# Kernel tuning notes

Hardware: AMD Instinct MI355X
Metric: run time of the kernel (lower is better)

Reference implementation:

```python
"""Hybrid diffusion / flow-matching backbone layer stack over latent tokens.

Inputs:
  x      (BATCH, SEQ, D_MODEL)     noisy latent tokens (flattened GRID_W-wide grid)
  c      (BATCH, D_MODEL)          per-sample conditioning vector
  ctx    (BATCH, CTX_LEN, D_MODEL) context tokens (un-noised prefix, no grid)
  c_ctx  (D_MODEL,)                learned constant conditioning for context tokens
  + per-layer parameters stacked along a leading DEPTH axis.
Output:
  (BATCH, SEQ, D_MODEL) latent stream after DEPTH layers and a final RMSNorm.

Each layer: adaLN-modulated RMSNorm -> ONE combined input projection whose columns
feed two parallel token mixers (bidirectional S5 diagonal SSM with GLU, and
differential attention with 2-D axial rotary) plus two per-channel branch gates;
each branch is projected to D_MODEL, merged by sigmoid gates, then one output
projection and a gated residual; then an adaLN-modulated SwiGLU FFN sub-layer.
Context tokens share all weights, use c_ctx for modulation and read only context.
"""
import math
import jax, jax.numpy as jnp
from jax import lax

D_MODEL = 2048
BATCH = 16
SEQ = 2048
DEPTH = 1

GRID_W = 64
CTX_LEN = 256
D_SSM = 1024
GROUP_CH = 16
SSM_GROUPS = D_SSM // GROUP_CH
SSM_STATE = 64
N_DIR = 2
DT_MIN = 1e-3
DT_MAX = 1e-1
N_HEADS = 8
HEAD_DIM = 64
V_DIM = 2 * HEAD_DIM
D_QK = N_HEADS * 2 * HEAD_DIM
D_ATTN = N_HEADS * V_DIM
ATTN_SCALE = HEAD_DIM ** -0.5
ROPE_AXIS_DIM = HEAD_DIM // 2
ROPE_BASE = 10000.0
Q_BLOCK = 128
D_FF = ((8 * D_MODEL + 3 * 256 - 1) // (3 * 256)) * 256
D_IN = D_SSM + 2 * D_QK + D_ATTN + 2 * D_MODEL
IN_SPLITS = (D_SSM, D_SSM + D_QK, D_SSM + 2 * D_QK, D_SSM + 2 * D_QK + D_ATTN,
             D_SSM + 2 * D_QK + D_ATTN + D_MODEL)
EPS = 1e-6


def rms_norm(x, g):
    xf = x.astype(jnp.float32)
    y = xf * lax.rsqrt(jnp.mean(xf * xf, axis=-1, keepdims=True) + EPS)
    return (y * g.astype(jnp.float32)).astype(x.dtype)


def modulate(h, shift, scale):
    return h * (1.0 + scale) + shift


def axial_rope_tables(rows):
    """cos/sin tables for 2-D axial rotary; each (rows*GRID_W, 1, 1, ROPE_AXIS_DIM//2)."""
    row = jnp.repeat(jnp.arange(rows, dtype=jnp.float32), GRID_W)
    col = jnp.tile(jnp.arange(GRID_W, dtype=jnp.float32), rows)
    inv = 1.0 / (ROPE_BASE ** (jnp.arange(0, ROPE_AXIS_DIM, 2, dtype=jnp.float32) / ROPE_AXIS_DIM))
    ang_r = (row[:, None] * inv)[:, None, None, :]
    ang_c = (col[:, None] * inv)[:, None, None, :]
    return jnp.cos(ang_r), jnp.sin(ang_r), jnp.cos(ang_c), jnp.sin(ang_c)


def rope_half(x, cos, sin):
    x1, x2 = jnp.split(x, 2, axis=-1)
    return jnp.concatenate([x1 * cos - x2 * sin, x2 * cos + x1 * sin], axis=-1)


def apply_axial_rope(x, tables):
    cos_r, sin_r, cos_c, sin_c = tables
    xr, xc = jnp.split(x.astype(jnp.float32), 2, axis=-1)
    out = jnp.concatenate([rope_half(xr, cos_r, sin_r), rope_half(xc, cos_c, sin_c)], axis=-1)
    return out.astype(x.dtype)


def s5_discretise(a_re, a_im, log_dt, b_re, b_im):
    """Zero-order hold: lam_bar = exp(lam*dt), B_bar = (lam_bar - 1)/lam * B."""
    lam = lax.complex(a_re.astype(jnp.float32), a_im.astype(jnp.float32))
    dt = jnp.exp(log_dt.astype(jnp.float32))[:, None]
    lam_bar = jnp.exp(lam * dt)
    b = lax.complex(b_re.astype(jnp.float32), b_im.astype(jnp.float32))
    b_bar = ((lam_bar - 1.0) / lam)[..., None] * b
    return lam_bar, b_bar


def linear_scan(lam_bar, bu):
    """h_t = lam_bar * h_{t-1} + bu_t, h_{-1} = 0; bu (B, L, G, P) complex."""
    a = jnp.broadcast_to(lam_bar, (1, bu.shape[1]) + lam_bar.shape)

    def combine(e1, e2):
        a1, b1 = e1
        a2, b2 = e2
        return a2 * a1, a2 * b1 + b2

    _, states = lax.associative_scan(combine, (a, bu), axis=1)
    return states


def s5_glu(y, w_glu, b_glu, dtype):
    z = jax.nn.gelu(y)
    return (z * jax.nn.sigmoid(z @ w_glu + b_glu)).astype(dtype)


def s5_branch(u_c, u_l, a_re, a_im, log_dt, b_re, b_im, c_re, c_im, d_skip, w_glu, b_glu, with_ctx):
    """Bidirectional S5 over context prefix and latent tokens.
    u_c (B, Lc, D_SSM), u_l (B, L, D_SSM). Latent scans start from the final
    context state of the same direction. Returns (y_ctx or None, y_lat)."""
    bsz, lc, _ = u_c.shape
    n_lat = u_l.shape[1]
    uc = u_c.astype(jnp.float32).reshape(bsz, lc, SSM_GROUPS, GROUP_CH)
    ul = u_l.astype(jnp.float32).reshape(bsz, n_lat, SSM_GROUPS, GROUP_CH)
    ys_c, ys_l = [], []
    for direction in range(N_DIR):
        rev = direction == 1
        lam_bar, b_bar = s5_discretise(a_re[direction], a_im[direction], log_dt[direction],
                                       b_re[direction], b_im[direction])
        c_mat = lax.complex(c_re[direction].astype(jnp.float32), c_im[direction].astype(jnp.float32))
        uc_d = jnp.flip(uc, axis=1) if rev else uc
        ul_d = jnp.flip(ul, axis=1) if rev else ul
        bu_c = jnp.einsum('blgc,gpc->blgp', uc_d.astype(jnp.complex64), b_bar)
        st_c = linear_scan(lam_bar, bu_c)
        bu_l = jnp.einsum('blgc,gpc->blgp', ul_d.astype(jnp.complex64), b_bar)
        bu_l = bu_l.at[:, 0].add(lam_bar * st_c[:, -1])
        st_l = linear_scan(lam_bar, bu_l)
        yl = jnp.real(jnp.einsum('blgp,gcp->blgc', st_l, c_mat))
        ys_l.append(jnp.flip(yl, axis=1) if rev else yl)
        if with_ctx:
            yc = jnp.real(jnp.einsum('blgp,gcp->blgc', st_c, c_mat))
            ys_c.append(jnp.flip(yc, axis=1) if rev else yc)
    d = d_skip.astype(jnp.float32).reshape(SSM_GROUPS, GROUP_CH)
    y_l = (ys_l[0] + ys_l[1] + d * ul).reshape(bsz, n_lat, D_SSM)
    y_l = s5_glu(y_l, w_glu, b_glu, u_l.dtype)
    y_c = None
    if with_ctx:
        y_c = (ys_c[0] + ys_c[1] + d * uc).reshape(bsz, lc, D_SSM)
        y_c = s5_glu(y_c, w_glu, b_glu, u_c.dtype)
    return y_c, y_l


def diff_attention(q, k, v, lam):
    """q (B,Lq,H,2,d), k (B,Lk,H,2,d), v (B,Lk,H,E) -> (B,Lq,H,E); (softmax1 - lam*softmax2) V."""
    s = jnp.einsum('bqhmd,bkhmd->bhmqk', q, k).astype(jnp.float32) * ATTN_SCALE
    p = jax.nn.softmax(s, axis=-1)
    p = p[:, :, 0] - lam * p[:, :, 1]
    return jnp.einsum('bhqk,bkhe->bqhe', p.astype(v.dtype), v)


def blocked_diff_attention(q, k, v, lam):
    """Sweep Q_BLOCK-query blocks over all keys (latent + context)."""
    bsz, n_lat, heads = q.shape[:3]
    nb = n_lat // Q_BLOCK
    qb = jnp.moveaxis(q.reshape(bsz, nb, Q_BLOCK, heads, 2, HEAD_DIM), 1, 0)
    ob = lax.map(lambda blk: diff_attention(blk, k, v, lam), qb)
    return jnp.moveaxis(ob, 0, 1).reshape(bsz, n_lat, heads, V_DIM)


def head_out(o, g, lam_init):
    return (rms_norm(o, g) * (1.0 - lam_init)).reshape(o.shape[0], o.shape[1], D_ATTN)


def branch_merge(y_ssm, o_attn, g_s, g_a, w_ps, w_pa, w_o):
    merged = jax.nn.sigmoid(g_s) * (y_ssm @ w_ps) + jax.nn.sigmoid(g_a) * (o_attn @ w_pa)
    return merged @ w_o


def swiglu(h, w_in, w_out):
    gate, up = jnp.split(h @ w_in, 2, axis=-1)
    return (jax.nn.silu(gate) * up) @ w_out


def setup_inputs(seed: int = 0) -> dict:
    key = jax.random.key(seed)
    ks = jax.random.split(key, 32)
    f32 = jnp.float32

    def nrm(k, shape, s):
        return jax.random.normal(k, shape, f32) * s

    ssm_shape = (DEPTH, N_DIR, SSM_GROUPS, SSM_STATE)
    return {
        "x": nrm(ks[0], (BATCH, SEQ, D_MODEL), 1.0),
        "c": nrm(ks[1], (BATCH, D_MODEL), 1.0),
        "ctx": nrm(ks[2], (BATCH, CTX_LEN, D_MODEL), 1.0),
        "c_ctx": nrm(ks[3], (D_MODEL,), 1.0),
        "w_ada": nrm(ks[4], (DEPTH, D_MODEL, 6 * D_MODEL), 0.5 * D_MODEL ** -0.5),
        "b_ada": nrm(ks[5], (DEPTH, 6 * D_MODEL), 0.02),
        "norm1_g": 1.0 + nrm(ks[6], (DEPTH, D_MODEL), 0.02),
        "w_in": nrm(ks[7], (DEPTH, D_MODEL, D_IN), D_MODEL ** -0.5),
        "ssm_a_re": -0.5 + nrm(ks[8], ssm_shape, 0.01),
        "ssm_a_im": jnp.pi * jnp.arange(SSM_STATE, dtype=f32) + nrm(ks[9], ssm_shape, 0.01),
        "ssm_log_dt": jax.random.uniform(ks[10], (DEPTH, N_DIR, SSM_GROUPS), f32,
                                         math.log(DT_MIN), math.log(DT_MAX)),
        "ssm_b_re": nrm(ks[11], ssm_shape + (GROUP_CH,), (2 * GROUP_CH) ** -0.5),
        "ssm_b_im": nrm(ks[12], ssm_shape + (GROUP_CH,), (2 * GROUP_CH) ** -0.5),
        "ssm_c_re": nrm(ks[13], (DEPTH, N_DIR, SSM_GROUPS, GROUP_CH, SSM_STATE), (2 * SSM_STATE) ** -0.5),
        "ssm_c_im": nrm(ks[14], (DEPTH, N_DIR, SSM_GROUPS, GROUP_CH, SSM_STATE), (2 * SSM_STATE) ** -0.5),
        "ssm_d": nrm(ks[15], (DEPTH, D_SSM), 1.0),
        "w_glu": nrm(ks[16], (DEPTH, D_SSM, D_SSM), D_SSM ** -0.5),
        "b_glu": nrm(ks[17], (DEPTH, D_SSM), 0.02),
        "lambda_q1": nrm(ks[18], (DEPTH, HEAD_DIM), 0.1),
        "lambda_k1": nrm(ks[19], (DEPTH, HEAD_DIM), 0.1),
        "lambda_q2": nrm(ks[20], (DEPTH, HEAD_DIM), 0.1),
        "lambda_k2": nrm(ks[21], (DEPTH, HEAD_DIM), 0.1),
        "subln_g": 1.0 + nrm(ks[22], (DEPTH, V_DIM), 0.02),
        "w_proj_ssm": nrm(ks[23], (DEPTH, D_SSM, D_MODEL), D_SSM ** -0.5),
        "w_proj_attn": nrm(ks[24], (DEPTH, D_ATTN, D_MODEL), D_ATTN ** -0.5),
        "w_out": nrm(ks[25], (DEPTH, D_MODEL, D_MODEL), D_MODEL ** -0.5),
        "norm2_g": 1.0 + nrm(ks[26], (DEPTH, D_MODEL), 0.02),
        "w_ffn_in": nrm(ks[27], (DEPTH, D_MODEL, 2 * D_FF), D_MODEL ** -0.5),
        "w_ffn_out": nrm(ks[28], (DEPTH, D_FF, D_MODEL), D_FF ** -0.5),
        "norm_f_g": 1.0 + nrm(ks[29], (D_MODEL,), 0.02),
    }


def reference(x, c, ctx, c_ctx, w_ada, b_ada, norm1_g, w_in, ssm_a_re, ssm_a_im, ssm_log_dt,
              ssm_b_re, ssm_b_im, ssm_c_re, ssm_c_im, ssm_d, w_glu, b_glu,
              lambda_q1, lambda_k1, lambda_q2, lambda_k2, subln_g,
              w_proj_ssm, w_proj_attn, w_out, norm2_g, w_ffn_in, w_ffn_out, norm_f_g):
    bsz, n_lat, _ = x.shape
    n_ctx = ctx.shape[1]
    rows = n_lat // GRID_W
    rope = axial_rope_tables(rows)
    silu_c = jax.nn.silu(c)
    silu_cc = jax.nn.silu(c_ctx)

    for li in range(DEPTH):
        with_ctx = li < DEPTH - 1
        lam_init = 0.8 - 0.6 * math.exp(-0.3 * li)
        mod = silu_c @ w_ada[li] + b_ada[li]
        mod_c = silu_cc @ w_ada[li] + b_ada[li]
        sh1, sc1, g1, sh2, sc2, g2 = jnp.split(mod[:, None, :], 6, axis=-1)
        sh1c, sc1c, g1c, sh2c, sc2c, g2c = jnp.split(mod_c, 6, axis=-1)

        h = modulate(rms_norm(x, norm1_g[li]), sh1, sc1)
        hc = modulate(rms_norm(ctx, norm1_g[li]), sh1c, sc1c)
        u, q, k, v, g_s, g_a = jnp.split(h @ w_in[li], IN_SPLITS, axis=-1)
        uc, qc, kc, vc, g_sc, g_ac = jnp.split(hc @ w_in[li], IN_SPLITS, axis=-1)

        y_ssm_c, y_ssm = s5_branch(uc, u, ssm_a_re[li], ssm_a_im[li], ssm_log_dt[li],
                                   ssm_b_re[li], ssm_b_im[li], ssm_c_re[li], ssm_c_im[li],
                                   ssm_d[li], w_glu[li], b_glu[li], with_ctx)

        lq1 = lambda_q1[li].astype(jnp.float32)
        lk1 = lambda_k1[li].astype(jnp.float32)
        lq2 = lambda_q2[li].astype(jnp.float32)
        lk2 = lambda_k2[li].astype(jnp.float32)
        lam = jnp.exp(jnp.sum(lq1 * lk1)) - jnp.exp(jnp.sum(lq2 * lk2)) + lam_init
        q = apply_axial_rope(q.reshape(bsz, n_lat, N_HEADS, 2, HEAD_DIM), rope)
        k = apply_axial_rope(k.reshape(bsz, n_lat, N_HEADS, 2, HEAD_DIM), rope)
        v = v.reshape(bsz, n_lat, N_HEADS, V_DIM)
        kc = kc.reshape(bsz, n_ctx, N_HEADS, 2, HEAD_DIM)
        vc = vc.reshape(bsz, n_ctx, N_HEADS, V_DIM)
        k_all = jnp.concatenate([k, kc], axis=1)
        v_all = jnp.concatenate([v, vc], axis=1)
        o = head_out(blocked_diff_attention(q, k_all, v_all, lam), subln_g[li], lam_init)

        x_mid = x + g1 * branch_merge(y_ssm, o, g_s, g_a, w_proj_ssm[li], w_proj_attn[li], w_out[li])

        if with_ctx:
            oc = diff_attention(qc.reshape(bsz, n_ctx, N_HEADS, 2, HEAD_DIM), kc, vc, lam)
            oc = head_out(oc, subln_g[li], lam_init)
            ctx = ctx + g1c * branch_merge(y_ssm_c, oc, g_sc, g_ac, w_proj_ssm[li],
                                           w_proj_attn[li], w_out[li])
            ctx = ctx + g2c * swiglu(modulate(rms_norm(ctx, norm2_g[li]), sh2c, sc2c),
                                     w_ffn_in[li], w_ffn_out[li])

        x = x_mid + g2 * swiglu(modulate(rms_norm(x_mid, norm2_g[li]), sh2, sc2),
                                w_ffn_in[li], w_ffn_out[li])

    return rms_norm(x, norm_f_g)
```

## Files before the change

kernel.hip:

```cpp
#include <hip/hip_runtime.h>
#include <hip/hip_cooperative_groups.h>
#include <cstdio>
#include <cstdint>
namespace cg = cooperative_groups;

#define LAS __attribute__((address_space(3)))
#define DI __device__ __forceinline__
typedef unsigned short bf16_t;
typedef short bf16x8 __attribute__((ext_vector_type(8)));
typedef float f32x4 __attribute__((ext_vector_type(4)));
typedef float f32x16 __attribute__((ext_vector_type(16)));
typedef unsigned u32x4 __attribute__((ext_vector_type(4)));
typedef unsigned u32x2 __attribute__((ext_vector_type(2)));
typedef float f32x2_t __attribute__((ext_vector_type(2)));
typedef __bf16 bf16x2_t __attribute__((ext_vector_type(2)));

constexpr int DM = 2048, NB = 16, SEQ = 2048, LCTX = 256, MLAT = NB * SEQ, MCTX = NB * LCTX, MTOT = MLAT + MCTX;
constexpr int KVLEN = SEQ + LCTX;
constexpr int DFF = 5632, DIN = 8192, NMOD = 6 * DM;
constexpr int TCH = 32;
constexpr int UROWS_PAD = 1280, UK = 768;
constexpr float QSCALE = 0.125f * 1.4426950408889634f;
constexpr int NTHREADS = 512;
constexpr int LDS_BYTES = 147456;

constexpr size_t MiB = 1u << 20;
constexpr size_t WS_WIN = 0, WS_WGLU = 32 * MiB, WS_WPS = 34 * MiB, WS_WPA = 38 * MiB, WS_WOUT = 42 * MiB, WS_WFI = 50 * MiB, WS_WFO = 94 * MiB;
constexpr size_t WS_BT3 = 116 * MiB, WS_BT1 = 164 * MiB, WS_MOD = 180 * MiB, WS_ROPE = 181 * MiB, WS_LAMS = 181 * MiB + 16384, WS_LAMT = 181 * MiB + 32768;
constexpr size_t WS_H = 182 * MiB, WS_OATT = 182 * MiB, WS_YSSM = 246 * MiB, WS_H2 = 182 * MiB;
constexpr size_t WS_UG = 326 * MiB, WS_S = 446 * MiB, WS_VT = 526 * MiB, WS_TMP = 326 * MiB, WS_HID = 326 * MiB;
constexpr size_t WS_Q = 598 * MiB, WS_Z = 598 * MiB, WS_K = 662 * MiB, WS_MERGED = 598 * MiB;
constexpr size_t WS_SGS = 734 * MiB, WS_SGA = 862 * MiB, WS_CGU = 990 * MiB, WS_ROWSS = 991 * MiB, WS_END = 992 * MiB;

DI unsigned pk2(float lo, float hi) { f32x2_t v = {lo, hi}; bf16x2_t b = __builtin_convertvector(v, bf16x2_t); return __builtin_bit_cast(unsigned, b); }
DI u32x2 pk4(f32x4 v) { u32x2 r; r.x = pk2(v[0], v[1]); r.y = pk2(v[2], v[3]); return r; }
DI float bf2f(unsigned h) { return __uint_as_float(h << 16); }
DI f32x4 unpk4(u32x2 w) { f32x4 r; r[0] = bf2f(w.x & 0xffffu); r[1] = bf2f(w.x >> 16); r[2] = bf2f(w.y & 0xffffu); r[3] = bf2f(w.y >> 16); return r; }
DI bf16_t f2bf1(float f) { return (bf16_t)(pk2(f, 0.f) & 0xffffu); }
DI float sigmoidf_(float x) { return __builtin_amdgcn_rcpf(1.f + __expf(-x)); }
DI float wave_sum(float v) {
#pragma unroll
    for (int o = 1; o < 64; o <<= 1) v += __shfl_xor(v, o);
    return v;
}

namespace pg8 {
constexpr int BM = 256, BK = 64, HALF = 128, HTB = HALF * BK * 2, STAGE_BYTES = 8 * HTB, NXCD = 8, WGM = 8;
__host__ __device__ __forceinline__ int lds_byte(int r, int c) { const int st = (r >> 4) * 2 + (c >> 5), rr = r & 15, cc = c & 31, ob = rr * 64 + cc * 2; return st * 1024 + (ob ^ (((ob >> 9) & 1) << 5)); }
__host__ __device__ __forceinline__ int perm32(int rho) { const int n = rho >> 4, i = rho & 15; return 8 * (i >> 2) + 4 * n + (i & 3); }
__host__ __device__ __forceinline__ void stage_rc(int b, int& R, int& C) { const int st = b / 1024, sb = b % 1024, swz = sb ^ (((sb >> 9) & 1) << 5); R = (st >> 1) * 16 + swz / 64; C = (st & 1) * 32 + (swz % 64) / 2; }

struct Unit { int pm, pn, bz; };
struct Gemm { const bf16_t* A; const bf16_t* Bt; int lda, ldb, K; size_t sA, sB; };

struct StaticOrder {
    int nM, nN, nB, nwg, G, c;
    DI void init(int nM_, int nN_, int nB_, int G_, int c_) { nM = nM_; nN = nN_; nB = nB_; nwg = nM_ * nN_; G = G_; c = c_; }
    DI bool next(int i, Unit& u) const {
        const int tot = nwg * nB; const long L = (long)i * G + c; if (L >= tot) return false;
        int wg = (int)L; { const int q = tot / NXCD, r = tot % NXCD, xcd = wg % NXCD, off = wg / NXCD; wg = (xcd < r ? xcd * (q + 1) : r * (q + 1) + (xcd - r) * q) + off; }
        u.bz = wg / nwg; const int wgid = wg % nwg;
        const int nig = WGM * nN, gid = wgid / nig, fm = gid * WGM, gsz = (nM - fm) < WGM ? (nM - fm) : WGM;
        u.pm = fm + ((wgid % nig) % gsz); u.pn = (wgid % nig) / gsz; return true;
    }
};
struct CtxOrder {
    int G, c;
    DI bool next(int i, Unit& u) const {
        const int L = i * G + c; if (L >= 16 * 12) return false;
        u.bz = 0; u.pm = 128 + L / 12; const int j = L % 12; u.pn = j < 4 ? j : j + 4; return true;
    }
};

template <class Epi, class Sched>
DI void gemm_phase(LAS unsigned char* lds, const Gemm g, const Sched& S, const Epi& E) {
    const int tid = threadIdx.x, wid = __builtin_amdgcn_readfirstlane(tid >> 6), lane = tid & 63, wr = wid >> 2, wc = wid & 3, fr = lane & 15, fq = lane >> 4;
    const int K = g.K, nt = K / BK;
    unsigned voffA[2], voffB[2];
#pragma unroll
    for (int i = 0; i < 2; ++i) { int R, C; stage_rc(tid * 16 + i * 8192, R, C); const int Rb = (R & ~31) + perm32(R & 31); voffA[i] = (unsigned)(R * g.lda + C) * 2u; voffB[i] = (unsigned)(Rb * g.ldb + C) * 2u; }
    const size_t kstep = (size_t)(BK * 2);
    const size_t hsA = (size_t)HALF * g.lda * 2, hsB = (size_t)HALF * g.ldb * 2;
    const unsigned ldsw = (unsigned)wid * 1024u;
    const int aoff = lds_byte(wr * 64 + fr, fq * 8), boff = lds_byte(wc * 32 + fr, fq * 8);
#define PG8_SA(b, h) (((b) * 2 + (h)) * HTB)
#define PG8_SB(b, h) ((4 + (b) * 2 + (h)) * HTB)
#define PG8_STAGE(bufoff, gbase, voff) do { _Pragma("unroll") for (int _i = 0; _i < 2; ++_i) \
        __builtin_amdgcn_global_load_lds((const unsigned*)((const char*)(gbase) + (voff)[_i]), (LAS unsigned*)(lds + (bufoff) + ldsw + _i * 8192), 16, 0, 0); } while (0)
#define PG8_LDA(dst, b, h) do { _Pragma("unroll") for (int m = 0; m < 4; ++m) _Pragma("unroll") for (int k = 0; k < 2; ++k) dst[m][k] = *(const LAS bf16x8*)(lds + PG8_SA(b, h) + aoff + m * 2048 + k * 1024); } while (0)
#define PG8_LDB(dst, b, h) do { _Pragma("unroll") for (int n = 0; n < 2; ++n) _Pragma("unroll") for (int k = 0; k < 2; ++k) dst[n][k] = *(const LAS bf16x8*)(lds + PG8_SB(b, h) + boff + n * 2048 + k * 1024); } while (0)
#define PG8_MMA(ai, bj, At, Bt) do { __builtin_amdgcn_s_setprio(1); _Pragma("unroll") for (int m = 0; m < 4; ++m) _Pragma("unroll") for (int n = 0; n < 2; ++n) _Pragma("unroll") for (int k = 0; k < 2; ++k) \
        acc[ai][bj][m][n] = __builtin_amdgcn_mfma_f32_16x16x32_bf16(Bt[n][k], At[m][k], acc[ai][bj][m][n], 0, 0, 0); __builtin_amdgcn_s_setprio(0); } while (0)
#define PG8_WAIT_V(n) asm volatile("s_waitcnt vmcnt(" #n ")" ::: "memory")
#define PG8_WAIT_L(n) asm volatile("s_waitcnt lgkmcnt(" #n ")" ::: "memory")
#define PG8_BAR __builtin_amdgcn_s_barrier()
#define PG8_SCHED __builtin_amdgcn_sched_barrier(0)
#define PG8_UA(u) ((const char*)g.A + ((size_t)(u).bz * g.sA + (size_t)(u).pm * BM * g.lda) * 2)
#define PG8_UB(u) ((const char*)g.Bt + ((size_t)(u).bz * g.sB + (size_t)(u).pn * BM * g.ldb) * 2)
    Unit cur, nxt; int ui = 0;
    if (!S.next(0, cur)) return;
    f32x4 acc[2][2][4][2];
#pragma unroll
    for (int a = 0; a < 2; ++a)
#pragma unroll
        for (int b = 0; b < 2; ++b)
#pragma unroll
            for (int m = 0; m < 4; ++m)
#pragma unroll
                for (int n = 0; n < 2; ++n) acc[a][b][m][n] = (f32x4){0.f, 0.f, 0.f, 0.f};
    bf16x8 At[4][2], B0[2][2], B1[2][2];
    const char* cA = PG8_UA(cur); const char* cB = PG8_UB(cur);
    PG8_STAGE(PG8_SB(0, 0), cB, voffB); PG8_STAGE(PG8_SB(0, 1), cB + hsB, voffB); PG8_STAGE(PG8_SA(0, 0), cA, voffA); PG8_STAGE(PG8_SA(0, 1), cA + hsA, voffA);
    if (wr == 1) PG8_BAR;
    PG8_WAIT_V(2); PG8_BAR;
    PG8_STAGE(PG8_SB(1, 0), cB + kstep, voffB); PG8_STAGE(PG8_SA(1, 0), cA + kstep, voffA); PG8_STAGE(PG8_SB(1, 1), cB + hsB + kstep, voffB);
    PG8_WAIT_V(6); PG8_BAR;
    for (;;) {
        const bool has_next = S.next(ui + 1, nxt);
        const char* nA = has_next ? PG8_UA(nxt) : cA; const char* nB = has_next ? PG8_UB(nxt) : cB;
        for (int t = 0; t < nt; t += 2) {
            const bool last = (t == nt - 2);
            const char* a1 = cA + (size_t)(t + 1) * kstep;
            const char* a2 = last ? nA : cA + (size_t)(t + 2) * kstep; const char* b2 = last ? nB : cB + (size_t)(t + 2) * kstep;
            const char* a3 = a2 + kstep; const char* b3 = b2 + kstep;
            PG8_LDB(B0, 0, 0); PG8_LDB(B1, 0, 1); PG8_SCHED; PG8_LDA(At, 0, 0); PG8_STAGE(PG8_SA(1, 1), a1 + hsA, voffA);
            PG8_WAIT_V(8); PG8_WAIT_L(0); PG8_BAR; PG8_MMA(0, 0, At, B0); PG8_MMA(0, 1, At, B1); PG8_BAR; PG8_SCHED;
            PG8_LDA(At, 0, 1); PG8_STAGE(PG8_SB(0, 0), b2, voffB); PG8_STAGE(PG8_SB(0, 1), b2 + hsB, voffB); PG8_STAGE(PG8_SA(0, 0), a2, voffA);
            PG8_WAIT_V(8); PG8_WAIT_L(0); PG8_BAR; PG8_MMA(1, 0, At, B0); PG8_MMA(1, 1, At, B1); PG8_BAR; PG8_SCHED;
            PG8_LDB(B0, 1, 0); PG8_LDB(B1, 1, 1); PG8_SCHED; PG8_LDA(At, 1, 0); PG8_STAGE(PG8_SA(0, 1), a2 + hsA, voffA);
            PG8_WAIT_V(8); PG8_WAIT_L(0); PG8_BAR; PG8_MMA(0, 0, At, B0); PG8_MMA(0, 1, At, B1); PG8_BAR; PG8_SCHED;
            PG8_LDA(At, 1, 1); PG8_STAGE(PG8_SB(1, 0), b3, voffB); PG8_STAGE(PG8_SB(1, 1), b3 + hsB, voffB); PG8_STAGE(PG8_SA(1, 0), a3, voffA);
            PG8_WAIT_V(8); PG8_WAIT_L(0); PG8_BAR; PG8_MMA(1, 0, At, B0); PG8_MMA(1, 1, At, B1); PG8_BAR; PG8_SCHED;
        }
        if (wr == 0) PG8_BAR;
        E(acc, cur, wr, wc, fr, fq);
        if (!has_next) break;
#pragma unroll
        for (int a = 0; a < 2; ++a)
#pragma unroll
            for (int b = 0; b < 2; ++b)
#pragma unroll
                for (int m = 0; m < 4; ++m)
#pragma unroll
                    for (int n = 0; n < 2; ++n) acc[a][b][m][n] = (f32x4){0.f, 0.f, 0.f, 0.f};
        cur = nxt; cA = nA; cB = nB; ++ui;
        if (wr == 1) PG8_BAR;
    }
    PG8_WAIT_V(0);
    PG8_BAR;
#undef PG8_SA
#undef PG8_SB
#undef PG8_STAGE
#undef PG8_LDA
#undef PG8_LDB
#undef PG8_MMA
#undef PG8_WAIT_V
#undef PG8_WAIT_L
#undef PG8_BAR
#undef PG8_SCHED
#undef PG8_UA
#undef PG8_UB
}

#define EPI_ARGS const f32x4 (&acc)[2][2][4][2], const Unit& u, int wr, int wc, int fr, int fq
#define EPI_ROWS _Pragma("unroll") for (int ai = 0; ai < 2; ++ai) _Pragma("unroll") for (int m = 0; m < 4; ++m)
#define EPI_BJ _Pragma("unroll") for (int bj = 0; bj < 2; ++bj)
DI u32x4 pk8(const f32x4 a, const f32x4 b) { u32x4 r; r.x = pk2(a[0], a[1]); r.y = pk2(a[2], a[3]); r.z = pk2(b[0], b[1]); r.w = pk2(b[2], b[3]); return r; }
DI void unpk8(const u32x4 w, f32x4& a, f32x4& b) { a[0] = bf2f(w.x & 0xffffu); a[1] = bf2f(w.x >> 16); a[2] = bf2f(w.y & 0xffffu); a[3] = bf2f(w.y >> 16); b[0] = bf2f(w.z & 0xffffu); b[1] = bf2f(w.z >> 16); b[2] = bf2f(w.w & 0xffffu); b[3] = bf2f(w.w >> 16); }
DI f32x4 sig4(const f32x4 v) { f32x4 s; s[0] = sigmoidf_(v[0]); s[1] = sigmoidf_(v[1]); s[2] = sigmoidf_(v[2]); s[3] = sigmoidf_(v[3]); return s; }

struct EpiInProj {
    bf16_t *Ug, *Q, *Kb, *Vt, *SGs, *SGa; const float* rope;
    DI void operator()(EPI_ARGS) const {
        const int pn = u.pn; const int rbase = u.pm * 256 + wr * 64 + fr;
        EPI_ROWS {
            const int r = rbase + ai * 128 + m * 16;
            const bool lat = r < MLAT;
            int b, t; if (lat) { b = r >> 11; t = r & 2047; } else { const int rr = r - MLAT; b = rr >> 8; t = rr & 255; }
            if (pn < 4) {
                EPI_BJ { const int col = pn * 256 + bj * 128 + wc * 32 + fq * 8; const int g = col >> 4, cc = col & 15;
                    bf16_t* p = Ug + (size_t)g * (UROWS_PAD * UK) + (size_t)(r >> 5) * UK + (r & 31) * 16 + cc; *(u32x4*)p = pk8(acc[ai][bj][m][0], acc[ai][bj][m][1]); }
            } else if (pn < 12) {
                const bool isq = pn < 8;
                const int pos = (wc & 1) ? (t & 63) : (t >> 6);
                const f32x4* rp = (const f32x4*)(rope + (pos * 16 + (fq & 1) * 8) * 2);
                f32x4 cs[4];
#pragma unroll
                for (int e = 0; e < 4; ++e) cs[e] = (f32x4){1.f, 0.f, 1.f, 0.f};
                if (lat) {
#pragma unroll
                    for (int e = 0; e < 4; ++e) cs[e] = rp[e];
                }
                const float sgn = (fq & 2) ? 1.f : -1.f;
                bf16_t* dst = isq ? Q + (size_t)r * 1024 : Kb + (size_t)(b * KVLEN + (lat ? t : SEQ + t)) * 1024;
                EPI_BJ {
                    f32x4 o[2];
#pragma unroll
                    for (int n = 0; n < 2; ++n)
#pragma unroll
                        for (int i = 0; i < 4; ++i) { const float v = acc[ai][bj][m][n][i]; const float pv = __shfl_xor(v, 32); const int e = n * 4 + i;
                            const float cc = cs[e >> 1][(e & 1) * 2], ss = cs[e >> 1][(e & 1) * 2 + 1]; o[n][i] = v * cc + sgn * pv * ss; }
                    if (isq) { o[0] = o[0] * QSCALE; o[1] = o[1] * QSCALE; }
                    const int col0 = (pn - (isq ? 4 : 8)) * 256 + bj * 128 + wc * 32 + fq * 8;
                    *(u32x4*)(dst + col0) = pk8(o[0], o[1]);
                }
            } else if (pn < 16) {
                const int kvpos = lat ? t : SEQ + t;
                EPI_BJ { const int colv = (pn - 12) * 256 + bj * 128 + wc * 32 + fq * 8; bf16_t* p = Vt + (size_t)(b * 1024 + colv) * KVLEN + kvpos;
                    const f32x4 v0 = acc[ai][bj][m][0], v1 = acc[ai][bj][m][1];
                    p[0] = f2bf1(v0[0]); p[KVLEN] = f2bf1(v0[1]); p[2 * KVLEN] = f2bf1(v0[2]); p[3 * KVLEN] = f2bf1(v0[3]);
                    p[4 * KVLEN] = f2bf1(v1[0]); p[5 * KVLEN] = f2bf1(v1[1]); p[6 * KVLEN] = f2bf1(v1[2]); p[7 * KVLEN] = f2bf1(v1[3]); }
            } else {
                bf16_t* dst = (pn < 24 ? SGs : SGa) + (size_t)r * 2048 + (pn - (pn < 24 ? 16 : 24)) * 256;
                EPI_BJ { const int col = bj * 128 + wc * 32 + fq * 8; *(u32x4*)(dst + col) = pk8(sig4(acc[ai][bj][m][0]), sig4(acc[ai][bj][m][1])); }
            }
        }
    }
};
struct EpiSsm1 {
    float* S;
    DI void operator()(EPI_ARGS) const {
        EPI_ROWS { const int r = u.pm * 256 + wr * 64 + fr + ai * 128 + m * 16; float* rowp = S + ((size_t)u.bz * UROWS_PAD + r) * 256;
            EPI_BJ { const int col = bj * 128 + wc * 32 + fq * 8; *(f32x4*)(rowp + col) = acc[ai][bj][m][0]; *(f32x4*)(rowp + col + 4) = acc[ai][bj][m][1]; } }
    }
};
DI float gelu_tanh(float y) { const float a = 1.5957691216057308f * (y + 0.044715f * y * y * y); return y * sigmoidf_(a); }
DI f32x4 gelu4(const f32x4 v) { f32x4 z; z[0] = gelu_tanh(v[0]); z[1] = gelu_tanh(v[1]); z[2] = gelu_tanh(v[2]); z[3] = gelu_tanh(v[3]); return z; }
struct EpiSsm3 {
    bf16_t* Z;
    DI void operator()(EPI_ARGS) const {
        EPI_ROWS { const int r = u.pm * 256 + wr * 64 + fr + ai * 128 + m * 16;
            EPI_BJ { const int coln = u.pn * 256 + bj * 128 + wc * 32 + fq * 8; const int t = coln >> 4, c = coln & 15;
                *(u32x4*)(Z + (size_t)(r * TCH + t) * 1024 + u.bz * 16 + c) = pk8(gelu4(acc[ai][bj][m][0]), gelu4(acc[ai][bj][m][1])); } }
    }
};
struct EpiGlu {
    const bf16_t* Z; const float* bglu; bf16_t* Y;
    DI void operator()(EPI_ARGS) const {
        EPI_ROWS { const int r = u.pm * 256 + wr * 64 + fr + ai * 128 + m * 16;
            EPI_BJ { const int col = u.pn * 256 + bj * 128 + wc * 32 + fq * 8; const f32x4 b0 = *(const f32x4*)(bglu + col), b1 = *(const f32x4*)(bglu + col + 4);
                f32x4 z0, z1; unpk8(*(const u32x4*)(Z + (size_t)r * 1024 + col), z0, z1);
                *(u32x4*)(Y + (size_t)r * 1024 + col) = pk8(z0 * sig4(acc[ai][bj][m][0] + b0), z1 * sig4(acc[ai][bj][m][1] + b1)); } }
    }
};
struct EpiProj1 {
    const bf16_t* SG; bf16_t* tmp;
    DI void operator()(EPI_ARGS) const {
        EPI_ROWS { const int r = u.pm * 256 + wr * 64 + fr + ai * 128 + m * 16;
            EPI_BJ { const int col = u.pn * 256 + bj * 128 + wc * 32 + fq * 8; f32x4 s0, s1; unpk8(*(const u32x4*)(SG + (size_t)r * 2048 + col), s0, s1);
                *(u32x4*)(tmp + (size_t)r * 2048 + col) = pk8(s0 * acc[ai][bj][m][0], s1 * acc[ai][bj][m][1]); } }
    }
};
struct EpiProj2 {
    const bf16_t* SG; const bf16_t* tmp; bf16_t* Mg;
    DI void operator()(EPI_ARGS) const {
        EPI_ROWS { const int r = u.pm * 256 + wr * 64 + fr + ai * 128 + m * 16;
            EPI_BJ { const int col = u.pn * 256 + bj * 128 + wc * 32 + fq * 8; f32x4 s0, s1, t0, t1; unpk8(*(const u32x4*)(SG + (size_t)r * 2048 + col), s0, s1);
                unpk8(*(const u32x4*)(tmp + (size_t)r * 2048 + col), t0, t1);
                *(u32x4*)(Mg + (size_t)r * 2048 + col) = pk8(t0 + s0 * acc[ai][bj][m][0], t1 + s1 * acc[ai][bj][m][1]); } }
    }
};
struct EpiResid {
    const float* base; const float* gate; float* out;
    DI void operator()(EPI_ARGS) const {
        EPI_ROWS { const int r = u.pm * 256 + wr * 64 + fr + ai * 128 + m * 16; const float* gp = gate + (size_t)(r >> 11) * NMOD;
            EPI_BJ { const int col = u.pn * 256 + bj * 128 + wc * 32 + fq * 8; const f32x4 g0 = *(const f32x4*)(gp + col), g1 = *(const f32x4*)(gp + col + 4);
                const float* bp = base + (size_t)r * 2048 + col; const f32x4 b0 = *(const f32x4*)(bp), b1 = *(const f32x4*)(bp + 4);
                float* op = out + (size_t)r * 2048 + col; *(f32x4*)(op) = b0 + g0 * acc[ai][bj][m][0]; *(f32x4*)(op + 4) = b1 + g1 * acc[ai][bj][m][1]; } }
    }
};
struct EpiMid {
    const float* x; const float* mod; const float* g2n; float* out; bf16_t* H2; float* rowss;
    DI void operator()(EPI_ARGS) const {
        EPI_ROWS { const int r = u.pm * 256 + wr * 64 + fr + ai * 128 + m * 16; const float* mr = mod + (size_t)(r >> 11) * NMOD; float ssq = 0.f;
            EPI_BJ { const int col = u.pn * 256 + bj * 128 + wc * 32 + fq * 8; const f32x4 g0 = *(const f32x4*)(mr + 2 * DM + col), g1 = *(const f32x4*)(mr + 2 * DM + col + 4);
                const float* bp = x + (size_t)r * 2048 + col; const f32x4 v0 = *(const f32x4*)(bp) + g0 * acc[ai][bj][m][0], v1 = *(const f32x4*)(bp + 4) + g1 * acc[ai][bj][m][1];
                float* op = out + (size_t)r * 2048 + col; *(f32x4*)(op) = v0; *(f32x4*)(op + 4) = v1;
                ssq += (v0[0] * v0[0] + v0[1] * v0[1]) + (v0[2] * v0[2] + v0[3] * v0[3]) + (v1[0] * v1[0] + v1[1] * v1[1]) + (v1[2] * v1[2] + v1[3] * v1[3]);
                const f32x4 n0 = *(const f32x4*)(g2n + col), n1 = *(const f32x4*)(g2n + col + 4), c0 = *(const f32x4*)(mr + 4 * DM + col), c1 = *(const f32x4*)(mr + 4 * DM + col + 4);
                *(u32x4*)(H2 + (size_t)r * 2048 + col) = pk8(v0 * n0 * (c0 + 1.f), v1 * n1 * (c1 + 1.f)); }
            ssq += __shfl_xor(ssq, 16); ssq += __shfl_xor(ssq, 32);
            if (fq == 0) atomicAdd(rowss + r, ssq); }
    }
};
struct EpiFfnIn {
    bf16_t* Hd; const float* rowss; const float* cgu;
    DI void operator()(EPI_ARGS) const {
        const float* cp = cgu + (size_t)((u.pm * 256) >> 11) * (2 * DFF) + u.pn * 256 + wc * 32 + fq * 8;
        const f32x4 cg0 = *(const f32x4*)(cp), cg1 = *(const f32x4*)(cp + 4), cu0 = *(const f32x4*)(cp + 128), cu1 = *(const f32x4*)(cp + 132);
        EPI_ROWS { const int r = u.pm * 256 + wr * 64 + fr + ai * 128 + m * 16;
            const float rstd = rsqrtf(rowss[r] * (1.f / DM) + 1e-6f);
            const int col = u.pn * 128 + wc * 32 + fq * 8;
            const f32x4 g0 = acc[ai][0][m][0] * rstd + cg0, g1 = acc[ai][0][m][1] * rstd + cg1, u0 = acc[ai][1][m][0] * rstd + cu0, u1 = acc[ai][1][m][1] * rstd + cu1;
            *(u32x4*)(Hd + (size_t)r * DFF + col) = pk8(g0 * sig4(g0) * u0, g1 * sig4(g1) * u1); }
    }
};
}

namespace att {
constexpr int KROWB = 272, VROWB = 144, KT_BYTES = 64 * KROWB, VT_BYTES = 128 * VROWB, BUF = KT_BYTES + VT_BYTES, XCH_OFF = 2 * BUF;
#define MFMA32(a, b, c) __builtin_amdgcn_mfma_f32_32x32x16_bf16((a), (b), (c), 0, 0, 0)
DI void attn_phase(LAS unsigned char* lds, const bf16_t* Q, const bf16_t* Kb, const bf16_t* Vt, bf16_t* O, const float* subln, const float* lamp, int G, int cblk) {
    const int tid = threadIdx.x, lane = tid & 63, w = __builtin_amdgcn_readfirstlane(tid >> 6), q32 = lane & 31, hi = lane >> 5;
    const int map = w >> 2;
    const float lam = lamp[0];
    const int krow = (q32 & ~12) | ((q32 & 4) << 1) | ((q32 & 8) >> 1);
    const int kdst = (tid >> 4) * KROWB + (tid & 15) * 16;
    const int vdst = KT_BYTES + (tid >> 3) * VROWB + (tid & 7) * 16;
    const int kfo = krow * KROWB + (map * 64 + hi * 8) * 2;
    const int vfo = KT_BYTES + q32 * VROWB + hi * 16;
    for (int L = cblk; L < NB * 8 * 16; L += G) {
        const int bh = L >> 4, qb = L & 15, b = bh >> 3, h = bh & 7;
        const int qrow = b * SEQ + qb * 128 + (w & 3) * 32 + q32;
        bf16x8 qf[4];
        { const bf16_t* qp = Q + (size_t)qrow * 1024 + h * 128 + map * 64 + hi * 8;
#pragma unroll
          for (int ds = 0; ds < 4; ++ds) qf[ds] = *(const bf16x8*)(qp + ds * 16); }
        const bf16_t* ksrc = Kb + ((size_t)(b * KVLEN) + (tid >> 4)) * 1024 + h * 128 + (tid & 15) * 8;
        const bf16_t* vsrc = Vt + ((size_t)(bh * 128) + (tid >> 3)) * KVLEN + (tid & 7) * 8;
        u32x4 kr0, kr1, vr0, vr1;
        kr0 = *(const u32x4*)(ksrc); kr1 = *(const u32x4*)(ksrc + 32 * 1024); vr0 = *(const u32x4*)(vsrc); vr1 = *(const u32x4*)(vsrc + (size_t)64 * KVLEN);
        *(LAS u32x4*)(lds + kdst) = kr0; *(LAS u32x4*)(lds + kdst + 32 * KROWB) = kr1; *(LAS u32x4*)(lds + vdst) = vr0; *(LAS u32x4*)(lds + vdst + 64 * VROWB) = vr1;
        __syncthreads();
        f32x16 o[4];
#pragma unroll
        for (int db = 0; db < 4; ++db)
#pragma unroll
            for (int r = 0; r < 16; ++r) o[db][r] = 0.f;
        float mrun = -1e30f, lsum = 0.f;
        for (int t = 0; t < KVLEN / 64; ++t) {
            const bool more = (t + 1 < KVLEN / 64);
            if (more) { const bf16_t* kp = ksrc + (size_t)(t + 1) * 64 * 1024; const bf16_t* vp = vsrc + (t + 1) * 64;
                kr0 = *(const u32x4*)(kp); kr1 = *(const u32x4*)(kp + 32 * 1024); vr0 = *(const u32x4*)(vp); vr1 = *(const u32x4*)(vp + (size_t)64 * KVLEN); }
            LAS unsigned char* bufp = lds + (t & 1) * BUF;
            f32x16 st[2];
#pragma unroll
            for (int kb = 0; kb < 2; ++kb) {
#pragma unroll
                for (int r = 0; r < 16; ++r) st[kb][r] = 0.f;
#pragma unroll
                for (int ds = 0; ds < 4; ++ds) { const bf16x8 a = *(const LAS bf16x8*)(bufp + kfo + kb * 32 * KROWB + ds * 32); st[kb] = MFMA32(a, qf[ds], st[kb]); }
            }
            float mx = st[0][0];
#pragma unroll
            for (int r = 1; r < 16; ++r) mx = fmaxf(mx, st[0][r]);
#pragma unroll
            for (int r = 0; r < 16; ++r) mx = fmaxf(mx, st[1][r]);
            mx = fmaxf(mx, __shfl_xor(mx, 32));
            if (__any(mx > mrun + 8.f)) {
                const float mn = fmaxf(mrun, mx); const float al = __builtin_amdgcn_exp2f(mrun - mn); lsum *= al; mrun = mn;
#pragma unroll
                for (int db = 0; db < 4; ++db)
#pragma unroll
                    for (int r = 0; r < 16; ++r) o[db][r] *= al;
            }
            float ps = 0.f;
#pragma unroll
            for (int kb = 0; kb < 2; ++kb)
#pragma unroll
                for (int r = 0; r < 16; ++r) { const float p = __builtin_amdgcn_exp2f(st[kb][r] - mrun); st[kb][r] = p; ps += p; }
            lsum += ps;
#pragma unroll
            for (int kb = 0; kb < 2; ++kb)
#pragma unroll
                for (int s = 0; s < 2; ++s) {
                    u32x4 pw; pw.x = pk2(st[kb][8 * s + 0], st[kb][8 * s + 1]); pw.y = pk2(st[kb][8 * s + 2], st[kb][8 * s + 3]); pw.z = pk2(st[kb][8 * s + 4], st[kb][8 * s + 5]); pw.w = pk2(st[kb][8 * s + 6], st[kb][8 * s + 7]);
                    const bf16x8 pb = __builtin_bit_cast(bf16x8, pw);
#pragma unroll
                    for (int db = 0; db < 4; ++db) { const bf16x8 a = *(const LAS bf16x8*)(bufp + vfo + db * 32 * VROWB + kb * 64 + s * 32); o[db] = MFMA32(a, pb, o[db]); }
                }
            if (more) { LAS unsigned char* nb = lds + ((t + 1) & 1) * BUF;
                *(LAS u32x4*)(nb + kdst) = kr0; *(LAS u32x4*)(nb + kdst + 32 * KROWB) = kr1; *(LAS u32x4*)(nb + vdst) = vr0; *(LAS u32x4*)(nb + vdst + 64 * VROWB) = vr1; }
            __syncthreads();
        }
        lsum += __shfl_xor(lsum, 32);
        const float inv = 1.f / lsum;
        LAS float* xp = (LAS float*)(lds + XCH_OFF) + ((w & 3) * 64) * 64 + lane;
        if (map == 1) {
#pragma unroll
            for (int db = 0; db < 4; ++db)
#pragma unroll
                for (int r = 0; r < 16; ++r) xp[(db * 16 + r) * 64] = o[db][r] * inv;
        }
        __syncthreads();
        if (map == 0) {
            float ss = 0.f;
#pragma unroll
            for (int db = 0; db < 4; ++db)
#pragma unroll
                for (int r = 0; r < 16; ++r) { const float v = o[db][r] * inv - lam * xp[(db * 16 + r) * 64]; o[db][r] = v; ss += v * v; }
            ss += __shfl_xor(ss, 32);
            const float rstd = rsqrtf(ss * (1.f / 128.f) + 1e-6f) * 0.8f;
            bf16_t* op = O + (size_t)qrow * 1024 + h * 128;
#pragma unroll
            for (int db = 0; db < 4; ++db)
#pragma unroll
                for (int r4 = 0; r4 < 4; ++r4) { const int d0 = 32 * db + 8 * r4 + 4 * hi; const f32x4 gv = *(const f32x4*)(subln + d0); f32x4 v;
                    v[0] = o[db][4 * r4 + 0] * rstd * gv[0]; v[1] = o[db][4 * r4 + 1] * rstd * gv[1]; v[2] = o[db][4 * r4 + 2] * rstd * gv[2]; v[3] = o[db][4 * r4 + 3] * rstd * gv[3];
                    *(u32x2*)(op + d0) = pk4(v); }
        }
    }
}
}

struct Args { const float* in[30]; float* out; unsigned char* ws; int ph_lo, ph_hi; };

DI void transpose_item(const float* W, int K, int Nsrc, bf16_t* WT, int dest_n0, int src_n0, int k0, LAS float* scr, int lane) {
#pragma unroll 8
    for (int i = 0; i < 32; ++i) { const int kk = 2 * i + (lane >> 5); scr[kk * 33 + (lane & 31)] = W[(size_t)(k0 + kk) * Nsrc + src_n0 + (lane & 31)]; }
    asm volatile("s_waitcnt lgkmcnt(0)" ::: "memory");
    const int c = lane & 7;
#pragma unroll
    for (int j = 0; j < 4; ++j) { const int n = (lane >> 3) + 8 * j; const LAS float* s = scr + (8 * c) * 33 + n;
        u32x4 o; o.x = pk2(s[0 * 33], s[1 * 33]); o.y = pk2(s[2 * 33], s[3 * 33]); o.z = pk2(s[4 * 33], s[5 * 33]); o.w = pk2(s[6 * 33], s[7 * 33]);
        *(u32x4*)(WT + (size_t)(dest_n0 + n) * K + k0 + 8 * c) = o; }
    asm volatile("s_waitcnt lgkmcnt(0)" ::: "memory");
}

DI void mod_item(LAS unsigned char* lds, const float* cvec, const float* cctx, const float* wada, const float* bada, float* mod, int it) {
    const int tid = threadIdx.x, lane = tid & 63, w = tid >> 6;
    LAS float* sl = (LAS float*)lds + w * (17 * 256);
    for (int idx = lane; idx < 17 * 256; idx += 64) { const int r = idx >> 8, kk = idx & 255; const float cv = (r < 16) ? cvec[r * DM + 256 * w + kk] : cctx[256 * w + kk]; sl[idx] = cv * sigmoidf_(cv); }
    asm volatile("s_waitcnt lgkmcnt(0)" ::: "memory");
    const int col = it * 64 + lane;
    float acc[17];
#pragma unroll
    for (int r = 0; r < 17; ++r) acc[r] = 0.f;
    const float* wp = wada + (size_t)(256 * w) * NMOD + col;
    for (int kk = 0; kk < 256; kk += 8) {
        float wv[8];
#pragma unroll
        for (int e = 0; e < 8; ++e) wv[e] = wp[(size_t)(kk + e) * NMOD];
#pragma unroll
        for (int r = 0; r < 17; ++r) { const f32x4 s0 = *(const LAS f32x4*)(sl + r * 256 + kk), s1 = *(const LAS f32x4*)(sl + r * 256 + kk + 4);
            acc[r] += s0[0] * wv[0] + s0[1] * wv[1] + s0[2] * wv[2] + s0[3] * wv[3] + s1[0] * wv[4] + s1[1] * wv[5] + s1[2] * wv[6] + s1[3] * wv[7]; }
    }
    __syncthreads();
    LAS float* red = (LAS float*)lds;
#pragma unroll
    for (int r = 0; r < 17; ++r) red[(w * 17 + r) * 64 + lane] = acc[r];
    __syncthreads();
    for (int idx = tid; idx < 17 * 64; idx += NTHREADS) { const int r = idx >> 6, l = idx & 63; float s = bada[it * 64 + l];
#pragma unroll
        for (int ww = 0; ww < 8; ++ww) s += red[(ww * 17 + r) * 64 + l];
        mod[(size_t)r * NMOD + it * 64 + l] = s; }
    __syncthreads();
}

DI void ssm_coef_item(LAS unsigned char* lds, const float* const* in, bf16_t* Bt3, bf16_t* Bt1, float* lamT, int g) {
    const int tid = threadIdx.x;
    LAS float* Lam = (LAS float*)lds;
    LAS float* Bb = Lam + 2 * 33 * 64 * 2;
    LAS float* Cm = Bb + 2 * 64 * 16 * 2;
    LAS float* Km = Cm + 2 * 16 * 64 * 2;
    const float* a_re = in[8]; const float* a_im = in[9]; const float* log_dt = in[10]; const float* b_re = in[11]; const float* b_im = in[12];
    const float* c_re = in[13]; const float* c_im = in[14]; const float* dsk = in[15];
    for (int idx = tid; idx < 2 * 33 * 64; idx += NTHREADS) {
        const int p = idx & 63, j = (idx >> 6) % 33, d = idx / (33 * 64);
        const double dt = exp((double)log_dt[d * 64 + g]); const double zr = (double)a_re[(d * 64 + g) * 64 + p] * dt, zi = (double)a_im[(d * 64 + g) * 64 + p] * dt;
        const double mag = exp(zr * j); double rev = zi * j * 0.15915494309189535; rev -= floor(rev + 0.5); const double ang = rev * 6.283185307179586;
        Lam[idx * 2] = (float)(mag * cos(ang)); Lam[idx * 2 + 1] = (float)(mag * sin(ang));
    }
    for (int idx = tid; idx < 2 * 64 * 16; idx += NTHREADS) {
        const int c = idx & 15, p = (idx >> 4) & 63, d = idx >> 10;
        const double dt = exp((double)log_dt[d * 64 + g]); const double lr = (double)a_re[(d * 64 + g) * 64 + p], li = (double)a_im[(d * 64 + g) * 64 + p];
        const double zr = lr * dt, zi = li * dt; const double mag = exp(zr); double rev = zi * 0.15915494309189535; rev -= floor(rev + 0.5); const double ang = rev * 6.283185307179586;
        const double er = mag * cos(ang) - 1.0, ei = mag * sin(ang);
        const double den = lr * lr + li * li; const double fr_ = (er * lr + ei * li) / den, fi_ = (ei * lr - er * li) / den;
        const double br = (double)b_re[((d * 64 + g) * 64 + p) * 16 + c], bi = (double)b_im[((d * 64 + g) * 64 + p) * 16 + c];
        Bb[idx * 2] = (float)(fr_ * br - fi_ * bi); Bb[idx * 2 + 1] = (float)(fr_ * bi + fi_ * br);
        const int c2 = (idx >> 6) & 15, p2 = idx & 63;
        Cm[idx * 2] = c_re[((d * 64 + g) * 16 + c2) * 64 + p2]; Cm[idx * 2 + 1] = c_im[((d * 64 + g) * 16 + c2) * 64 + p2];
    }
    __syncthreads();
    {
        const int cp = tid & 15, c = (tid >> 4) & 15, d = tid >> 8;
        for (int j = 0; j < 32; ++j) {
            float a = 0.f;
            for (int p = 0; p < 64; ++p) {
                const float cr = Cm[((d * 16 + c) * 64 + p) * 2], ci = Cm[((d * 16 + c) * 64 + p) * 2 + 1];
                const float lr = Lam[((d * 33 + j) * 64 + p) * 2], li = Lam[((d * 33 + j) * 64 + p) * 2 + 1];
                const float br = Bb[((d * 64 + p) * 16 + cp) * 2], bi = Bb[((d * 64 + p) * 16 + cp) * 2 + 1];
                const float vr = cr * lr - ci * li, vi = cr * li + ci * lr;
                a += vr * br - vi * bi;
            }
            Km[((d * 32 + j) * 16 + c) * 16 + cp] = a;
        }
    }
    __syncthreads();
    bf16_t* B3 = Bt3 + (size_t)g * 512 * UK;
    for (int idx = tid; idx < 512 * 96; idx += NTHREADS) {
        const int n = idx / 96, k0 = (idx % 96) * 8; const int t = n >> 4, c = n & 15;
        float v[8];
        if (k0 < 512) {
            const int s = k0 >> 4, c0 = k0 & 15;
#pragma unroll
            for (int e = 0; e < 8; ++e) { const int cp = c0 + e; float x;
                if (s < t) x = Km[((0 * 32 + (t - s)) * 16 + c) * 16 + cp];
                else if (s > t) x = Km[((1 * 32 + (s - t)) * 16 + c) * 16 + cp];
                else x = Km[(c) * 16 + cp] + Km[((32) * 16 + c) * 16 + cp] + (c == cp ? dsk[g * 16 + c] : 0.f);
                v[e] = x; }
        } else {
            const int kk = k0 - 512, sec = kk >> 6, p0 = kk & 63, d = sec >> 1, part = sec & 1; const int jj = d == 0 ? t + 1 : TCH - t;
#pragma unroll
            for (int e = 0; e < 8; ++e) { const int p = p0 + e;
                const float cr = Cm[((d * 16 + c) * 64 + p) * 2], ci = Cm[((d * 16 + c) * 64 + p) * 2 + 1];
                const float lr = Lam[((d * 33 + jj) * 64 + p) * 2], li = Lam[((d * 33 + jj) * 64 + p) * 2 + 1];
                v[e] = part == 0 ? (cr * lr - ci * li) : -(cr * li + ci * lr); }
        }
        u32x4 o; o.x = pk2(v[0], v[1]); o.y = pk2(v[2], v[3]); o.z = pk2(v[4], v[5]); o.w = pk2(v[6], v[7]);
        *(u32x4*)(B3 + (size_t)n * UK + k0) = o;
    }
    bf16_t* B1 = Bt1 + (size_t)g * 256 * 512;
    for (int idx = tid; idx < 256 * 64; idx += NTHREADS) {
        const int n = idx >> 6, k0 = (idx & 63) * 8; const int s = k0 >> 4, c0 = k0 & 15; const int d = n >> 7, part = (n >> 6) & 1, p = n & 63;
        const int ee = d == 0 ? (TCH - 1 - s) : s;
        const float lr = Lam[((d * 33 + ee) * 64 + p) * 2], li = Lam[((d * 33 + ee) * 64 + p) * 2 + 1];
        float v[8];
#pragma unroll
        for (int e = 0; e < 8; ++e) { const float br = Bb[((d * 64 + p) * 16 + c0 + e) * 2], bi = Bb[((d * 64 + p) * 16 + c0 + e) * 2 + 1]; v[e] = part == 0 ? (lr * br - li * bi) : (lr * bi + li * br); }
        u32x4 o; o.x = pk2(v[0], v[1]); o.y = pk2(v[2], v[3]); o.z = pk2(v[4], v[5]); o.w = pk2(v[6], v[7]);
        *(u32x4*)(B1 + (size_t)n * 512 + k0) = o;
    }
    for (int idx = tid; idx < 128; idx += NTHREADS) { const int d = idx >> 6, p = idx & 63; lamT[((g * 2 + d) * 64 + p) * 2] = Lam[((d * 33 + 32) * 64 + p) * 2]; lamT[((g * 2 + d) * 64 + p) * 2 + 1] = Lam[((d * 33 + 32) * 64 + p) * 2 + 1]; }
    __syncthreads();
}

DI void normmod_row(const float* xr, const float* gv, const float* sh, const float* sc, bf16_t* orow, int lane) {
    f32x4 v[8]; float ss = 0.f;
#pragma unroll
    for (int j = 0; j < 8; ++j) { v[j] = *(const f32x4*)(xr + 4 * lane + 256 * j); ss += (v[j][0] * v[j][0] + v[j][1] * v[j][1]) + (v[j][2] * v[j][2] + v[j][3] * v[j][3]); }
    const float rstd = rsqrtf(wave_sum(ss) * (1.f / DM) + 1e-6f);
#pragma unroll
    for (int j = 0; j < 8; ++j) { const int c = 4 * lane + 256 * j; const f32x4 g4 = *(const f32x4*)(gv + c), s4 = *(const f32x4*)(sh + c), c4 = *(const f32x4*)(sc + c);
        const f32x4 y = (v[j] * rstd * g4) * (c4 + 1.f) + s4; *(u32x2*)(orow + c) = pk4(y); }
}

constexpr int NPH = 14;
__global__ void __launch_bounds__(NTHREADS, 2) fwd_kernel(Args args) {
    extern __shared__ __attribute__((aligned(16))) unsigned char lds_raw[];
    LAS unsigned char* lds = (LAS unsigned char*)lds_raw;
    cg::grid_group grid = cg::this_grid();
    const int tid = threadIdx.x, lane = tid & 63, wave = __builtin_amdgcn_readfirstlane(tid >> 6);
    const int G = gridDim.x, cb = blockIdx.x;
    const int gw = cb * 8 + wave, NGW = G * 8;
    unsigned char* ws = args.ws;
    const float* x = args.in[0]; float* out = args.out;
    bf16_t* Wt_in = (bf16_t*)(ws + WS_WIN); bf16_t* Wt_glu = (bf16_t*)(ws + WS_WGLU); bf16_t* Wt_ps = (bf16_t*)(ws + WS_WPS); bf16_t* Wt_pa = (bf16_t*)(ws + WS_WPA);
    bf16_t* Wt_out = (bf16_t*)(ws + WS_WOUT); bf16_t* Wt_fi = (bf16_t*)(ws + WS_WFI); bf16_t* Wt_fo = (bf16_t*)(ws + WS_WFO);
    bf16_t* Bt3 = (bf16_t*)(ws + WS_BT3); bf16_t* Bt1 = (bf16_t*)(ws + WS_BT1);
    float* mod = (float*)(ws + WS_MOD); float* rope = (float*)(ws + WS_ROPE); float* lamS = (float*)(ws + WS_LAMS); float* lamT = (float*)(ws + WS_LAMT);
    bf16_t* Hb = (bf16_t*)(ws + WS_H); bf16_t* Oatt = (bf16_t*)(ws + WS_OATT); bf16_t* Yssm = (bf16_t*)(ws + WS_YSSM); bf16_t* H2 = (bf16_t*)(ws + WS_H2);
    bf16_t* Ug = (bf16_t*)(ws + WS_UG); float* Sst = (float*)(ws + WS_S); bf16_t* Vt = (bf16_t*)(ws + WS_VT); bf16_t* tmp = (bf16_t*)(ws + WS_TMP); bf16_t* Hid = (bf16_t*)(ws + WS_HID);
    bf16_t* Qb = (bf16_t*)(ws + WS_Q); bf16_t* Zb = (bf16_t*)(ws + WS_Z); bf16_t* Kb = (bf16_t*)(ws + WS_K); bf16_t* Mg = (bf16_t*)(ws + WS_MERGED);
    bf16_t* SGs = (bf16_t*)(ws + WS_SGS); bf16_t* SGa = (bf16_t*)(ws + WS_SGA); float* cgu = (float*)(ws + WS_CGU); float* rowss = (float*)(ws + WS_ROWSS);
    const int lo = args.ph_lo, hi_ph = args.ph_hi;
#define IN(k) (lo <= (k) && (k) < hi_ph)
#define SEAM(k) do { if (IN(k) && IN((k) + 1)) grid.sync(); } while (0)

    if (IN(0)) {
        if (cb == 0) {
            for (int idx = tid; idx < 64 * 16; idx += NTHREADS) { const int pos = idx >> 4, f = idx & 15; const float inv = powf(10000.f, -(float)f / 16.f); const float a = (float)pos * inv; rope[idx * 2] = cosf(a); rope[idx * 2 + 1] = sinf(a); }
            if (tid == 0) { float s1 = 0.f, s2 = 0.f; for (int i = 0; i < 64; ++i) { s1 += args.in[18][i] * args.in[19][i]; s2 += args.in[20][i] * args.in[21][i]; } lamS[0] = expf(s1) - expf(s2) + 0.2f; }
        }
        for (int it = cb; it < 192 + 64; it += G) {
            if (it < 192) mod_item(lds, args.in[1], args.in[3], args.in[4], args.in[5], mod, it);
            else ssm_coef_item(lds, args.in, Bt3, Bt1, lamT, it - 192);
        }
        {
            LAS float* scr = (LAS float*)(lds + wave * 16384);
            constexpr int I0 = 32 * 256, I1 = 16 * 32, I2 = 16 * 64, I3 = 16 * 64, I4 = 32 * 64, I5 = 32 * 352, I6 = 88 * 64;
            constexpr int NIT = I0 + I1 + I2 + I3 + I4 + I5 + I6;
            for (int it = gw; it < NIT; it += NGW) {
                int r = it;
                if (r < I0) { const int nblk = 256, kb = r / nblk, nb = r % nblk; transpose_item(args.in[7], DM, DIN, Wt_in, nb * 32, nb * 32, kb * 64, scr, lane); continue; } r -= I0;
                if (r < I1) { const int nblk = 32, kb = r / nblk, nb = r % nblk; transpose_item(args.in[16], 1024, 1024, Wt_glu, nb * 32, nb * 32, kb * 64, scr, lane); continue; } r -= I1;
                if (r < I2) { const int nblk = 64, kb = r / nblk, nb = r % nblk; transpose_item(args.in[23], 1024, DM, Wt_ps, nb * 32, nb * 32, kb * 64, scr, lane); continue; } r -= I2;
                if (r < I3) { const int nblk = 64, kb = r / nblk, nb = r % nblk; transpose_item(args.in[24], 1024, DM, Wt_pa, nb * 32, nb * 32, kb * 64, scr, lane); continue; } r -= I3;
                if (r < I4) { const int nblk = 64, kb = r / nblk, nb = r % nblk; transpose_item(args.in[25], DM, DM, Wt_out, nb * 32, nb * 32, kb * 64, scr, lane); continue; } r -= I4;
                if (r < I5) { const int nblk = 352, kb = r / nblk, nb = r % nblk; const int n0 = nb * 32, tile = n0 >> 8, within = n0 & 255;
                    const int src = within < 128 ? tile * 128 + within : DFF + tile * 128 + (within - 128);
                    transpose_item(args.in[27], DM, 2 * DFF, Wt_fi, n0, src, kb * 64, scr, lane); continue; } r -= I5;
                { const int nblk = 64, kb = r / nblk, nb = r % nblk; transpose_item(args.in[28], DFF, DM, Wt_fo, nb * 32, nb * 32, kb * 64, scr, lane); }
            }
        }
    }
    SEAM(0);
    if (IN(1)) {
        for (int i = cb * NTHREADS + tid; i < MLAT; i += G * NTHREADS) rowss[i] = 0.f;
        {
            LAS float* sh = (LAS float*)lds;
            for (int i = tid; i < NB * DM / 4; i += NTHREADS) { const int b = i / (DM / 4), k4 = i % (DM / 4); *(LAS f32x4*)(sh + b * DM + k4 * 4) = *(const f32x4*)(mod + (size_t)b * NMOD + 3 * DM + k4 * 4); }
            __syncthreads();
            for (int n = gw; n < 2 * DFF; n += NGW) {
                f32x4 w0[4], w1[4];
#pragma unroll
                for (int j = 0; j < 4; ++j) pg8::unpk8(*(const u32x4*)(Wt_fi + (size_t)n * DM + j * 512 + lane * 8), w0[j], w1[j]);
                float myv = 0.f;
#pragma unroll 1
                for (int b = 0; b < NB; ++b) { float a = 0.f;
#pragma unroll
                    for (int j = 0; j < 4; ++j) { const f32x4 s0 = *(const LAS f32x4*)(sh + b * DM + j * 512 + lane * 8), s1 = *(const LAS f32x4*)(sh + b * DM + j * 512 + lane * 8 + 4);
                        a += (s0[0] * w0[j][0] + s0[1] * w0[j][1]) + (s0[2] * w0[j][2] + s0[3] * w0[j][3]) + (s1[0] * w1[j][0] + s1[1] * w1[j][1]) + (s1[2] * w1[j][2] + s1[3] * w1[j][3]); }
                    a = wave_sum(a); if (lane == b) myv = a; }
                if (lane < NB) cgu[(size_t)lane * (2 * DFF) + n] = myv;
            }
            __syncthreads();
        }
        for (int row = gw; row < MTOT; row += NGW) {
            const float* xr = row < MLAT ? x + (size_t)row * DM : args.in[2] + (size_t)(row - MLAT) * DM;
            const float* mr = mod + (size_t)(row < MLAT ? (row >> 11) : 16) * NMOD;
            normmod_row(xr, args.in[6], mr, mr + DM, Hb + (size_t)row * DM, lane);
        }
    }
    SEAM(1);
    if (IN(2)) {
        pg8::Gemm g{Hb, Wt_in, DM, DM, DM, 0, 0};
        pg8::EpiInProj E{Ug, Qb, Kb, Vt, SGs, SGa, rope};
        { pg8::StaticOrder S; S.init(MLAT / 256, DIN / 256, 1, G, cb); pg8::gemm_phase(lds, g, S, E); }
        { pg8::CtxOrder S{G, cb}; pg8::gemm_phase(lds, g, S, E); }
    }
    SEAM(2);
    if (IN(3)) {
        pg8::Gemm g{Ug, Bt1, UK, 512, 512, (size_t)UROWS_PAD * UK, (size_t)256 * 512};
        pg8::EpiSsm1 E{Sst};
        pg8::StaticOrder S; S.init(UROWS_PAD / 256, 1, 64, G, cb); pg8::gemm_phase(lds, g, S, E);
    }
    SEAM(3);
    if (IN(4)) {
        for (int idx = cb * NTHREADS + tid; idx < NB * 64 * 2 * 64; idx += G * NTHREADS) {
            const int p = idx & 63, d = (idx >> 6) & 1, g = (idx >> 7) & 63, b = idx >> 13;
            const float lr = lamT[((g * 2 + d) * 64 + p) * 2], li = lamT[((g * 2 + d) * 64 + p) * 2 + 1];
            const float* Sg = Sst + (size_t)g * UROWS_PAD * 256 + d * 128 + p;
            bf16_t* Up = Ug + (size_t)g * (UROWS_PAD * UK) + 512 + d * 128 + p;
            float hr = 0.f, hi = 0.f;
#pragma unroll
            for (int kk = 0; kk < 8; ++kk) { const int k = d ? 7 - kk : kk; const float* sp = Sg + (size_t)(1024 + b * 8 + k) * 256; const float sr = sp[0], si = sp[64];
                const float nr = lr * hr - li * hi + sr, ni = lr * hi + li * hr + si; hr = nr; hi = ni; }
#pragma unroll 8
            for (int kk = 0; kk < 64; ++kk) { const int k = d ? 63 - kk : kk; const int row = b * 64 + k; bf16_t* up = Up + (size_t)row * UK; up[0] = f2bf1(hr); up[64] = f2bf1(hi);
                const float* sp = Sg + (size_t)row * 256; const float sr = sp[0], si = sp[64];
                const float nr = lr * hr - li * hi + sr, ni = lr * hi + li * hr + si; hr = nr; hi = ni; }
        }
        att::attn_phase(lds, Qb, Kb, Vt, Oatt, args.in[22], lamS, G, cb);
    }
    SEAM(4);
    if (IN(5)) {
        pg8::Gemm g{Ug, Bt3, UK, UK, UK, (size_t)UROWS_PAD * UK, (size_t)512 * UK};
        pg8::EpiSsm3 E{Zb};
        pg8::StaticOrder S; S.init(4, 2, 64, G, cb); pg8::gemm_phase(lds, g, S, E);
    }
    SEAM(5);
    if (IN(6)) {
        pg8::Gemm g{Zb, Wt_glu, 1024, 1024, 1024, 0, 0};
        pg8::EpiGlu E{Zb, args.in[17], Yssm};
        pg8::StaticOrder S; S.init(MLAT / 256, 4, 1, G, cb); pg8::gemm_phase(lds, g, S, E);
    }
    SEAM(6);
    if (IN(7)) {
        pg8::Gemm g{Yssm, Wt_ps, 1024, 1024, 1024, 0, 0};
        pg8::EpiProj1 E{SGs, tmp};
        pg8::StaticOrder S; S.init(MLAT / 256, 8, 1, G, cb); pg8::gemm_phase(lds, g, S, E);
    }
    SEAM(7);
    if (IN(8)) {
        pg8::Gemm g{Oatt, Wt_pa, 1024, 1024, 1024, 0, 0};
        pg8::EpiProj2 E{SGa, tmp, Mg};
        pg8::StaticOrder S; S.init(MLAT / 256, 8, 1, G, cb); pg8::gemm_phase(lds, g, S, E);
    }
    SEAM(8);
    if (IN(9)) {
        pg8::Gemm g{Mg, Wt_out, DM, DM, DM, 0, 0};
        pg8::EpiMid E{x, mod, args.in[26], out, H2, rowss};
        pg8::StaticOrder S; S.init(MLAT / 256, 8, 1, G, cb); pg8::gemm_phase(lds, g, S, E);
    }
    SEAM(9);
    if (IN(11)) {
        pg8::Gemm g{H2, Wt_fi, DM, DM, DM, 0, 0};
        pg8::EpiFfnIn E{Hid, rowss, cgu};
        pg8::StaticOrder S; S.init(MLAT / 256, 44, 1, G, cb); pg8::gemm_phase(lds, g, S, E);
    }
    SEAM(11);
    if (IN(12)) {
        pg8::Gemm g{Hid, Wt_fo, DFF, DFF, DFF, 0, 0};
        pg8::EpiResid E{out, mod + 5 * DM, out};
        pg8::StaticOrder S; S.init(MLAT / 256, 8, 1, G, cb); pg8::gemm_phase(lds, g, S, E);
    }
    SEAM(12);
    if (IN(13)) {
        const float* gf = args.in[29];
        for (int row = gw; row < MLAT; row += NGW) {
            float* xr = out + (size_t)row * DM; f32x4 v[8]; float ss = 0.f;
#pragma unroll
            for (int j = 0; j < 8; ++j) { v[j] = *(const f32x4*)(xr + 4 * lane + 256 * j); ss += (v[j][0] * v[j][0] + v[j][1] * v[j][1]) + (v[j][2] * v[j][2] + v[j][3] * v[j][3]); }
            const float rstd = rsqrtf(wave_sum(ss) * (1.f / DM) + 1e-6f);
#pragma unroll
            for (int j = 0; j < 8; ++j) { const int c = 4 * lane + 256 * j; const f32x4 g4 = *(const f32x4*)(gf + c); *(f32x4*)(xr + c) = v[j] * rstd * g4; }
        }
    }
#undef IN
#undef SEAM
}

#ifndef SEGMENTS
#define SEGMENTS 0, 14
#endif
extern "C" void kernel_launch(void* const* d_in, const int* in_sizes, int n_in, void* d_out, int out_size, void* d_ws, size_t ws_size, hipStream_t stream) {
    static int grid = 0;
    if (grid == 0) {
        if (n_in != 30 || out_size != MLAT * DM || ws_size < WS_END) { fprintf(stderr, "kernel_launch: unexpected shapes (n_in %d out %d ws %zu)\n", n_in, out_size, ws_size); grid = -1; return; }
        int dev = 0, cus = 0, per_cu = 0;
        (void)hipGetDevice(&dev);
        (void)hipDeviceGetAttribute(&cus, hipDeviceAttributeMultiprocessorCount, dev);
        if (hipFuncSetAttribute((const void*)fwd_kernel, hipFuncAttributeMaxDynamicSharedMemorySize, LDS_BYTES) != hipSuccess) { fprintf(stderr, "kernel_launch: hipFuncSetAttribute failed\n"); grid = -1; return; }
        if (hipOccupancyMaxActiveBlocksPerMultiprocessor(&per_cu, (const void*)fwd_kernel, NTHREADS, LDS_BYTES) != hipSuccess || per_cu < 1) { fprintf(stderr, "kernel_launch: occupancy query says %d\n", per_cu); per_cu = 1; }
        (void)hipGetLastError();
        grid = cus * per_cu;
        fprintf(stderr, "kernel_launch: grid %d (cus %d x %d)\n", grid, cus, per_cu);
    }
    if (grid < 0) return;
    Args a{};
    for (int i = 0; i < 30; ++i) a.in[i] = (const float*)d_in[i];
    a.out = (float*)d_out; a.ws = (unsigned char*)d_ws;
    const int segs[] = {SEGMENTS};
    for (int si = 0; si + 1 < (int)(sizeof(segs) / sizeof(int)); si += 2) {
        a.ph_lo = segs[si]; a.ph_hi = segs[si + 1];
        void* kargs[] = {&a};
        hipError_t e = hipLaunchCooperativeKernel((const void*)fwd_kernel, dim3(grid), dim3(NTHREADS), kargs, LDS_BYTES, stream);
        if (e != hipSuccess) fprintf(stderr, "kernel_launch: cooperative launch failed: %s (grid %d)\n", hipGetErrorString(e), grid);
    }
}
```

Before: 5.061 ms.

## Unfuse FFN norm into separate phase, dynamic-queue prologue with faster transposes and SSM coefs

Removes the fused rowss/cgu trick, in which the FFN-input norm was folded into the GEMM epilogue with precomputed conditioning products. Replaces it with a separate normmod row phase that writes H2 before the FFN-in GEMM. The prologue now uses an atomic-counter work queue over SSM coefficient items, a 128-column mod item and 64x64 transpose tiles. The SSM coefficient setup computes the Lambda powers by recurrence and runs a vectorized inner product. The cost is an extra full pass over the activations and a memset per launch, in exchange for a cheaper prologue and a simpler epilogue.

Measured after the change: 4.977 ms. About the same (-1.7%).

```diff
diff --git a/kernel.hip b/kernel.hip
--- a/kernel.hip
+++ b/kernel.hip
@@ -26,11 +26,11 @@
 
 constexpr size_t MiB = 1u << 20;
 constexpr size_t WS_WIN = 0, WS_WGLU = 32 * MiB, WS_WPS = 34 * MiB, WS_WPA = 38 * MiB, WS_WOUT = 42 * MiB, WS_WFI = 50 * MiB, WS_WFO = 94 * MiB;
-constexpr size_t WS_BT3 = 116 * MiB, WS_BT1 = 164 * MiB, WS_MOD = 180 * MiB, WS_ROPE = 181 * MiB, WS_LAMS = 181 * MiB + 16384, WS_LAMT = 181 * MiB + 32768;
+constexpr size_t WS_BT3 = 116 * MiB, WS_BT1 = 164 * MiB, WS_MOD = 180 * MiB, WS_ROPE = 181 * MiB, WS_LAMS = 181 * MiB + 16384, WS_LAMT = 181 * MiB + 32768, WS_CTR = 181 * MiB + 131072;
 constexpr size_t WS_H = 182 * MiB, WS_OATT = 182 * MiB, WS_YSSM = 246 * MiB, WS_H2 = 182 * MiB;
 constexpr size_t WS_UG = 326 * MiB, WS_S = 446 * MiB, WS_VT = 526 * MiB, WS_TMP = 326 * MiB, WS_HID = 326 * MiB;
 constexpr size_t WS_Q = 598 * MiB, WS_Z = 598 * MiB, WS_K = 662 * MiB, WS_MERGED = 598 * MiB;
-constexpr size_t WS_SGS = 734 * MiB, WS_SGA = 862 * MiB, WS_CGU = 990 * MiB, WS_ROWSS = 991 * MiB, WS_END = 992 * MiB;
+constexpr size_t WS_SGS = 734 * MiB, WS_SGA = 862 * MiB, WS_END = 990 * MiB;
 
 DI unsigned pk2(float lo, float hi) { f32x2_t v = {lo, hi}; bf16x2_t b = __builtin_convertvector(v, bf16x2_t); return __builtin_bit_cast(unsigned, b); }
 DI u32x2 pk4(f32x4 v) { u32x2 r; r.x = pk2(v[0], v[1]); r.y = pk2(v[2], v[3]); return r; }
@@ -269,30 +269,13 @@
                 float* op = out + (size_t)r * 2048 + col; *(f32x4*)(op) = b0 + g0 * acc[ai][bj][m][0]; *(f32x4*)(op + 4) = b1 + g1 * acc[ai][bj][m][1]; } }
     }
 };
-struct EpiMid {
-    const float* x; const float* mod; const float* g2n; float* out; bf16_t* H2; float* rowss;
+struct EpiFfnIn {
+    bf16_t* Hd;
     DI void operator()(EPI_ARGS) const {
-        EPI_ROWS { const int r = u.pm * 256 + wr * 64 + fr + ai * 128 + m * 16; const float* mr = mod + (size_t)(r >> 11) * NMOD; float ssq = 0.f;
-            EPI_BJ { const int col = u.pn * 256 + bj * 128 + wc * 32 + fq * 8; const f32x4 g0 = *(const f32x4*)(mr + 2 * DM + col), g1 = *(const f32x4*)(mr + 2 * DM + col + 4);
-                const float* bp = x + (size_t)r * 2048 + col; const f32x4 v0 = *(const f32x4*)(bp) + g0 * acc[ai][bj][m][0], v1 = *(const f32x4*)(bp + 4) + g1 * acc[ai][bj][m][1];
-                float* op = out + (size_t)r * 2048 + col; *(f32x4*)(op) = v0; *(f32x4*)(op + 4) = v1;
-                ssq += (v0[0] * v0[0] + v0[1] * v0[1]) + (v0[2] * v0[2] + v0[3] * v0[3]) + (v1[0] * v1[0] + v1[1] * v1[1]) + (v1[2] * v1[2] + v1[3] * v1[3]);
-                const f32x4 n0 = *(const f32x4*)(g2n + col), n1 = *(const f32x4*)(g2n + col + 4), c0 = *(const f32x4*)(mr + 4 * DM + col), c1 = *(const f32x4*)(mr + 4 * DM + col + 4);
-                *(u32x4*)(H2 + (size_t)r * 2048 + col) = pk8(v0 * n0 * (c0 + 1.f), v1 * n1 * (c1 + 1.f)); }
-            ssq += __shfl_xor(ssq, 16); ssq += __shfl_xor(ssq, 32);
-            if (fq == 0) atomicAdd(rowss + r, ssq); }
-    }
-};
-struct EpiFfnIn {
-    bf16_t* Hd; const float* rowss; const float* cgu;
-    DI void operator()(EPI_ARGS) const {
-        const float* cp = cgu + (size_t)((u.pm * 256) >> 11) * (2 * DFF) + u.pn * 256 + wc * 32 + fq * 8;
-        const f32x4 cg0 = *(const f32x4*)(cp), cg1 = *(const f32x4*)(cp + 4), cu0 = *(const f32x4*)(cp + 128), cu1 = *(const f32x4*)(cp + 132);
         EPI_ROWS { const int r = u.pm * 256 + wr * 64 + fr + ai * 128 + m * 16;
-            const float rstd = rsqrtf(rowss[r] * (1.f / DM) + 1e-6f);
             const int col = u.pn * 128 + wc * 32 + fq * 8;
-            const f32x4 g0 = acc[ai][0][m][0] * rstd + cg0, g1 = acc[ai][0][m][1] * rstd + cg1, u0 = acc[ai][1][m][0] * rstd + cu0, u1 = acc[ai][1][m][1] * rstd + cu1;
-            *(u32x4*)(Hd + (size_t)r * DFF + col) = pk8(g0 * sig4(g0) * u0, g1 * sig4(g1) * u1); }
+            const f32x4 g0 = acc[ai][0][m][0], g1 = acc[ai][0][m][1];
+            *(u32x4*)(Hd + (size_t)r * DFF + col) = pk8(g0 * sig4(g0) * acc[ai][1][m][0], g1 * sig4(g1) * acc[ai][1][m][1]); }
     }
 };
 }
@@ -403,7 +386,7 @@
 }
 }
 
-struct Args { const float* in[30]; float* out; unsigned char* ws; int ph_lo, ph_hi; };
+struct Args { const float* in[30]; float* out; unsigned char* ws; int ph_lo, ph_hi, seg, pad; };
 
 DI void transpose_item(const float* W, int K, int Nsrc, bf16_t* WT, int dest_n0, int src_n0, int k0, LAS float* scr, int lane) {
 #pragma unroll 8
@@ -447,44 +430,92 @@
     __syncthreads();
 }
 
+DI void transpose_tile64(const float* W, int K, int Nsrc, bf16_t* WT, int dest_n0, int src_n0, int k0, LAS float* scr, int lane) {
+    f32x4 v[16];
+    const float* src = W + (size_t)(k0 + (lane >> 4)) * Nsrc + src_n0 + (lane & 15) * 4;
+#pragma unroll
+    for (int i = 0; i < 16; ++i) v[i] = *(const f32x4*)(src + (size_t)(4 * i) * Nsrc);
+#pragma unroll
+    for (int i = 0; i < 16; ++i) { LAS float* p = scr + (4 * i + (lane >> 4)) * 65 + (lane & 15) * 4; p[0] = v[i][0]; p[1] = v[i][1]; p[2] = v[i][2]; p[3] = v[i][3]; }
+    asm volatile("s_waitcnt lgkmcnt(0)" ::: "memory");
+    const int c = lane & 7;
+#pragma unroll
+    for (int j = 0; j < 8; ++j) { const int n = (lane >> 3) + 8 * j; const LAS float* s = scr + (8 * c) * 65 + n;
+        u32x4 o; o.x = pk2(s[0 * 65], s[1 * 65]); o.y = pk2(s[2 * 65], s[3 * 65]); o.z = pk2(s[4 * 65], s[5 * 65]); o.w = pk2(s[6 * 65], s[7 * 65]);
+        *(u32x4*)(WT + (size_t)(dest_n0 + n) * K + k0 + 8 * c) = o; }
+    asm volatile("s_waitcnt lgkmcnt(0)" ::: "memory");
+}
+
+DI void mod_item128(LAS unsigned char* lds, const float* cvec, const float* cctx, const float* wada, const float* bada, float* mod, int it) {
+    const int tid = threadIdx.x, lane = tid & 63, w = tid >> 6;
+    LAS float* sl = (LAS float*)lds + w * (17 * 256);
+    for (int idx = lane; idx < 17 * 256; idx += 64) { const int r = idx >> 8, kk = idx & 255; const float cv = (r < 16) ? cvec[r * DM + 256 * w + kk] : cctx[256 * w + kk]; sl[idx] = cv * sigmoidf_(cv); }
+    asm volatile("s_waitcnt lgkmcnt(0)" ::: "memory");
+    const int col = it * 128 + 2 * lane;
+    float a0[17], a1[17];
+#pragma unroll
+    for (int r = 0; r < 17; ++r) { a0[r] = 0.f; a1[r] = 0.f; }
+    const float* wp = wada + (size_t)(256 * w) * NMOD + col;
+    for (int kk = 0; kk < 256; kk += 32) {
+        f32x2_t wv[32];
+#pragma unroll
+        for (int e = 0; e < 32; ++e) wv[e] = *(const f32x2_t*)(wp + (size_t)(kk + e) * NMOD);
+#pragma unroll
+        for (int r = 0; r < 17; ++r) {
+#pragma unroll
+            for (int q = 0; q < 8; ++q) { const f32x4 s4 = *(const LAS f32x4*)(sl + r * 256 + kk + 4 * q);
+                a0[r] += s4[0] * wv[4 * q][0] + s4[1] * wv[4 * q + 1][0] + s4[2] * wv[4 * q + 2][0] + s4[3] * wv[4 * q + 3][0];
+                a1[r] += s4[0] * wv[4 * q][1] + s4[1] * wv[4 * q + 1][1] + s4[2] * wv[4 * q + 2][1] + s4[3] * wv[4 * q + 3][1]; }
+        }
+    }
+    __syncthreads();
+    LAS float* red = (LAS float*)lds;
+#pragma unroll
+    for (int r = 0; r < 17; ++r) { red[(w * 17 + r) * 128 + 2 * lane] = a0[r]; red[(w * 17 + r) * 128 + 2 * lane + 1] = a1[r]; }
+    __syncthreads();
+    for (int idx = tid; idx < 17 * 128; idx += NTHREADS) { const int r = idx >> 7, c = idx & 127; float s = bada[it * 128 + c];
+#pragma unroll
+        for (int ww = 0; ww < 8; ++ww) s += red[(ww * 17 + r) * 128 + c];
+        mod[(size_t)r * NMOD + it * 128 + c] = s; }
+}
+
 DI void ssm_coef_item(LAS unsigned char* lds, const float* const* in, bf16_t* Bt3, bf16_t* Bt1, float* lamT, int g) {
     const int tid = threadIdx.x;
     LAS float* Lam = (LAS float*)lds;
     LAS float* Bb = Lam + 2 * 33 * 64 * 2;
     LAS float* Cm = Bb + 2 * 64 * 16 * 2;
-    LAS float* Km = Cm + 2 * 16 * 64 * 2;
+    LAS float* Km = Cm + 2 * 16 * 130;
     const float* a_re = in[8]; const float* a_im = in[9]; const float* log_dt = in[10]; const float* b_re = in[11]; const float* b_im = in[12];
     const float* c_re = in[13]; const float* c_im = in[14]; const float* dsk = in[15];
-    for (int idx = tid; idx < 2 * 33 * 64; idx += NTHREADS) {
-        const int p = idx & 63, j = (idx >> 6) % 33, d = idx / (33 * 64);
-        const double dt = exp((double)log_dt[d * 64 + g]); const double zr = (double)a_re[(d * 64 + g) * 64 + p] * dt, zi = (double)a_im[(d * 64 + g) * 64 + p] * dt;
-        const double mag = exp(zr * j); double rev = zi * j * 0.15915494309189535; rev -= floor(rev + 0.5); const double ang = rev * 6.283185307179586;
-        Lam[idx * 2] = (float)(mag * cos(ang)); Lam[idx * 2 + 1] = (float)(mag * sin(ang));
-    }
-    for (int idx = tid; idx < 2 * 64 * 16; idx += NTHREADS) {
-        const int c = idx & 15, p = (idx >> 4) & 63, d = idx >> 10;
+    if (tid < 128) {
+        const int d = tid >> 6, p = tid & 63;
         const double dt = exp((double)log_dt[d * 64 + g]); const double lr = (double)a_re[(d * 64 + g) * 64 + p], li = (double)a_im[(d * 64 + g) * 64 + p];
         const double zr = lr * dt, zi = li * dt; const double mag = exp(zr); double rev = zi * 0.15915494309189535; rev -= floor(rev + 0.5); const double ang = rev * 6.283185307179586;
-        const double er = mag * cos(ang) - 1.0, ei = mag * sin(ang);
-        const double den = lr * lr + li * li; const double fr_ = (er * lr + ei * li) / den, fi_ = (ei * lr - er * li) / den;
-        const double br = (double)b_re[((d * 64 + g) * 64 + p) * 16 + c], bi = (double)b_im[((d * 64 + g) * 64 + p) * 16 + c];
-        Bb[idx * 2] = (float)(fr_ * br - fi_ * bi); Bb[idx * 2 + 1] = (float)(fr_ * bi + fi_ * br);
-        const int c2 = (idx >> 6) & 15, p2 = idx & 63;
-        Cm[idx * 2] = c_re[((d * 64 + g) * 16 + c2) * 64 + p2]; Cm[idx * 2 + 1] = c_im[((d * 64 + g) * 16 + c2) * 64 + p2];
-    }
+        const double er = mag * cos(ang), ei = mag * sin(ang);
+        double pr = 1.0, pi = 0.0;
+        for (int j = 0; j <= 32; ++j) { Lam[((d * 33 + j) * 64 + p) * 2] = (float)pr; Lam[((d * 33 + j) * 64 + p) * 2 + 1] = (float)pi; const double nr = pr * er - pi * ei, ni = pr * ei + pi * er; pr = nr; pi = ni; }
+        const double den = lr * lr + li * li; const double e1 = er - 1.0; const double fr_ = (e1 * lr + ei * li) / den, fi_ = (ei * lr - e1 * li) / den;
+        const float* brp = b_re + ((size_t)(d * 64 + g) * 64 + p) * 16; const float* bip = b_im + ((size_t)(d * 64 + g) * 64 + p) * 16;
+#pragma unroll
+        for (int c = 0; c < 16; ++c) { const double br = (double)brp[c], bi = (double)bip[c]; Bb[((d * 64 + p) * 16 + c) * 2] = (float)(fr_ * br - fi_ * bi); Bb[((d * 64 + p) * 16 + c) * 2 + 1] = (float)(fr_ * bi + fi_ * br); }
+    }
+    for (int idx = tid; idx < 2 * 16 * 64; idx += NTHREADS) { const int p = idx & 63, c = (idx >> 6) & 15, d = idx >> 10;
+        Cm[(d * 16 + c) * 130 + p * 2] = c_re[((d * 64 + g) * 16 + c) * 64 + p]; Cm[(d * 16 + c) * 130 + p * 2 + 1] = c_im[((d * 64 + g) * 16 + c) * 64 + p]; }
     __syncthreads();
     {
-        const int cp = tid & 15, c = (tid >> 4) & 15, d = tid >> 8;
-        for (int j = 0; j < 32; ++j) {
-            float a = 0.f;
+        const int q4 = tid & 3, c = (tid >> 2) & 15, djl = tid >> 6;
+        for (int rnd = 0; rnd < 8; ++rnd) {
+            const int dj = rnd * 8 + djl, d = dj >> 5, j = dj & 31;
+            float a0 = 0.f, a1 = 0.f, a2 = 0.f, a3 = 0.f;
+            const LAS float* cmp = Cm + (d * 16 + c) * 130; const LAS float* lmp = Lam + ((d * 33 + j) * 64) * 2; const LAS float* bbp = Bb + (d * 64 * 16 + 4 * q4) * 2;
+#pragma unroll 4
             for (int p = 0; p < 64; ++p) {
-                const float cr = Cm[((d * 16 + c) * 64 + p) * 2], ci = Cm[((d * 16 + c) * 64 + p) * 2 + 1];
-                const float lr = Lam[((d * 33 + j) * 64 + p) * 2], li = Lam[((d * 33 + j) * 64 + p) * 2 + 1];
-                const float br = Bb[((d * 64 + p) * 16 + cp) * 2], bi = Bb[((d * 64 + p) * 16 + cp) * 2 + 1];
-                const float vr = cr * lr - ci * li, vi = cr * li + ci * lr;
-                a += vr * br - vi * bi;
+                const f32x2_t cv = *(const LAS f32x2_t*)(cmp + p * 2), lv = *(const LAS f32x2_t*)(lmp + p * 2);
+                const f32x4 b01 = *(const LAS f32x4*)(bbp + p * 32), b23 = *(const LAS f32x4*)(bbp + p * 32 + 4);
+                const float vr = cv[0] * lv[0] - cv[1] * lv[1], vi = cv[0] * lv[1] + cv[1] * lv[0];
+                a0 += vr * b01[0] - vi * b01[1]; a1 += vr * b01[2] - vi * b01[3]; a2 += vr * b23[0] - vi * b23[1]; a3 += vr * b23[2] - vi * b23[3];
             }
-            Km[((d * 32 + j) * 16 + c) * 16 + cp] = a;
+            *(LAS f32x4*)(Km + ((d * 32 + j) * 16 + c) * 16 + 4 * q4) = (f32x4){a0, a1, a2, a3};
         }
     }
     __syncthreads();
@@ -504,7 +535,7 @@
             const int kk = k0 - 512, sec = kk >> 6, p0 = kk & 63, d = sec >> 1, part = sec & 1; const int jj = d == 0 ? t + 1 : TCH - t;
 #pragma unroll
             for (int e = 0; e < 8; ++e) { const int p = p0 + e;
-                const float cr = Cm[((d * 16 + c) * 64 + p) * 2], ci = Cm[((d * 16 + c) * 64 + p) * 2 + 1];
+                const float cr = Cm[(d * 16 + c) * 130 + p * 2], ci = Cm[(d * 16 + c) * 130 + p * 2 + 1];
                 const float lr = Lam[((d * 33 + jj) * 64 + p) * 2], li = Lam[((d * 33 + jj) * 64 + p) * 2 + 1];
                 v[e] = part == 0 ? (cr * lr - ci * li) : -(cr * li + ci * lr); }
         }
@@ -553,7 +584,7 @@
     bf16_t* Hb = (bf16_t*)(ws + WS_H); bf16_t* Oatt = (bf16_t*)(ws + WS_OATT); bf16_t* Yssm = (bf16_t*)(ws + WS_YSSM); bf16_t* H2 = (bf16_t*)(ws + WS_H2);
     bf16_t* Ug = (bf16_t*)(ws + WS_UG); float* Sst = (float*)(ws + WS_S); bf16_t* Vt = (bf16_t*)(ws + WS_VT); bf16_t* tmp = (bf16_t*)(ws + WS_TMP); bf16_t* Hid = (bf16_t*)(ws + WS_HID);
     bf16_t* Qb = (bf16_t*)(ws + WS_Q); bf16_t* Zb = (bf16_t*)(ws + WS_Z); bf16_t* Kb = (bf16_t*)(ws + WS_K); bf16_t* Mg = (bf16_t*)(ws + WS_MERGED);
-    bf16_t* SGs = (bf16_t*)(ws + WS_SGS); bf16_t* SGa = (bf16_t*)(ws + WS_SGA); float* cgu = (float*)(ws + WS_CGU); float* rowss = (float*)(ws + WS_ROWSS);
+    bf16_t* SGs = (bf16_t*)(ws + WS_SGS); bf16_t* SGa = (bf16_t*)(ws + WS_SGA);
     const int lo = args.ph_lo, hi_ph = args.ph_hi;
 #define IN(k) (lo <= (k) && (k) < hi_ph)
 #define SEAM(k) do { if (IN(k) && IN((k) + 1)) grid.sync(); } while (0)
@@ -563,50 +594,37 @@
             for (int idx = tid; idx < 64 * 16; idx += NTHREADS) { const int pos = idx >> 4, f = idx & 15; const float inv = powf(10000.f, -(float)f / 16.f); const float a = (float)pos * inv; rope[idx * 2] = cosf(a); rope[idx * 2 + 1] = sinf(a); }
             if (tid == 0) { float s1 = 0.f, s2 = 0.f; for (int i = 0; i < 64; ++i) { s1 += args.in[18][i] * args.in[19][i]; s2 += args.in[20][i] * args.in[21][i]; } lamS[0] = expf(s1) - expf(s2) + 0.2f; }
         }
-        for (int it = cb; it < 192 + 64; it += G) {
-            if (it < 192) mod_item(lds, args.in[1], args.in[3], args.in[4], args.in[5], mod, it);
-            else ssm_coef_item(lds, args.in, Bt3, Bt1, lamT, it - 192);
-        }
         {
-            LAS float* scr = (LAS float*)(lds + wave * 16384);
-            constexpr int I0 = 32 * 256, I1 = 16 * 32, I2 = 16 * 64, I3 = 16 * 64, I4 = 32 * 64, I5 = 32 * 352, I6 = 88 * 64;
-            constexpr int NIT = I0 + I1 + I2 + I3 + I4 + I5 + I6;
-            for (int it = gw; it < NIT; it += NGW) {
-                int r = it;
-                if (r < I0) { const int nblk = 256, kb = r / nblk, nb = r % nblk; transpose_item(args.in[7], DM, DIN, Wt_in, nb * 32, nb * 32, kb * 64, scr, lane); continue; } r -= I0;
-                if (r < I1) { const int nblk = 32, kb = r / nblk, nb = r % nblk; transpose_item(args.in[16], 1024, 1024, Wt_glu, nb * 32, nb * 32, kb * 64, scr, lane); continue; } r -= I1;
-                if (r < I2) { const int nblk = 64, kb = r / nblk, nb = r % nblk; transpose_item(args.in[23], 1024, DM, Wt_ps, nb * 32, nb * 32, kb * 64, scr, lane); continue; } r -= I2;
-                if (r < I3) { const int nblk = 64, kb = r / nblk, nb = r % nblk; transpose_item(args.in[24], 1024, DM, Wt_pa, nb * 32, nb * 32, kb * 64, scr, lane); continue; } r -= I3;
-                if (r < I4) { const int nblk = 64, kb = r / nblk, nb = r % nblk; transpose_item(args.in[25], DM, DM, Wt_out, nb * 32, nb * 32, kb * 64, scr, lane); continue; } r -= I4;
-                if (r < I5) { const int nblk = 352, kb = r / nblk, nb = r % nblk; const int n0 = nb * 32, tile = n0 >> 8, within = n0 & 255;
-                    const int src = within < 128 ? tile * 128 + within : DFF + tile * 128 + (within - 128);
-                    transpose_item(args.in[27], DM, 2 * DFF, Wt_fi, n0, src, kb * 64, scr, lane); continue; } r -= I5;
-                { const int nblk = 64, kb = r / nblk, nb = r % nblk; transpose_item(args.in[28], DFF, DM, Wt_fo, nb * 32, nb * 32, kb * 64, scr, lane); }
+            constexpr int T0 = 32 * 128, T1 = 16 * 16, T2 = 16 * 32, T3 = 16 * 32, T4 = 32 * 32, T5 = 32 * 176, T6 = 88 * 32;
+            constexpr int NITEMS = 64 + 96 + (T0 + T1 + T2 + T3 + T4 + T5 + T6) / 8;
+            LAS int* qslot = (LAS int*)(lds + LDS_BYTES - 16);
+            int* ctr = (int*)(ws + WS_CTR) + args.seg * 16;
+            LAS float* scr = (LAS float*)(lds + wave * 16640);
+            for (;;) {
+                __syncthreads();
+                if (tid == 0) *qslot = atomicAdd(ctr, 1);
+                __syncthreads();
+                const int it = *qslot;
+                if (it >= NITEMS) break;
+                if (it < 64) { if (args.pad & 1) ssm_coef_item(lds, args.in, Bt3, Bt1, lamT, it); }
+                else if (it < 160) { if (args.pad & 2) mod_item128(lds, args.in[1], args.in[3], args.in[4], args.in[5], mod, it - 64); }
+                else if (args.pad & 4) {
+                    int r = (it - 160) * 8 + wave;
+                    if (r < T0) { const int nblk = 128, kb = r / nblk, nb = r % nblk; transpose_tile64(args.in[7], DM, DIN, Wt_in, nb * 64, nb * 64, kb * 64, scr, lane); }
+                    else if ((r -= T0) < T1) { const int nblk = 16, kb = r / nblk, nb = r % nblk; transpose_tile64(args.in[16], 1024, 1024, Wt_glu, nb * 64, nb * 64, kb * 64, scr, lane); }
+                    else if ((r -= T1) < T2) { const int nblk = 32, kb = r / nblk, nb = r % nblk; transpose_tile64(args.in[23], 1024, DM, Wt_ps, nb * 64, nb * 64, kb * 64, scr, lane); }
+                    else if ((r -= T2) < T3) { const int nblk = 32, kb = r / nblk, nb = r % nblk; transpose_tile64(args.in[24], 1024, DM, Wt_pa, nb * 64, nb * 64, kb * 64, scr, lane); }
+                    else if ((r -= T3) < T4) { const int nblk = 32, kb = r / nblk, nb = r % nblk; transpose_tile64(args.in[25], DM, DM, Wt_out, nb * 64, nb * 64, kb * 64, scr, lane); }
+                    else if ((r -= T4) < T5) { const int nblk = 176, kb = r / nblk, nb = r % nblk; const int n0 = nb * 64, tile = n0 >> 8, within = n0 & 255;
+                        const int src = within < 128 ? tile * 128 + within : DFF + tile * 128 + (within - 128);
+                        transpose_tile64(args.in[27], DM, 2 * DFF, Wt_fi, n0, src, kb * 64, scr, lane); }
+                    else { r -= T5; const int nblk = 32, kb = r / nblk, nb = r % nblk; transpose_tile64(args.in[28], DFF, DM, Wt_fo, nb * 64, nb * 64, kb * 64, scr, lane); }
+                }
             }
         }
     }
     SEAM(0);
     if (IN(1)) {
-        for (int i = cb * NTHREADS + tid; i < MLAT; i += G * NTHREADS) rowss[i] = 0.f;
-        {
-            LAS float* sh = (LAS float*)lds;
-            for (int i = tid; i < NB * DM / 4; i += NTHREADS) { const int b = i / (DM / 4), k4 = i % (DM / 4); *(LAS f32x4*)(sh + b * DM + k4 * 4) = *(const f32x4*)(mod + (size_t)b * NMOD + 3 * DM + k4 * 4); }
-            __syncthreads();
-            for (int n = gw; n < 2 * DFF; n += NGW) {
-                f32x4 w0[4], w1[4];
-#pragma unroll
-                for (int j = 0; j < 4; ++j) pg8::unpk8(*(const u32x4*)(Wt_fi + (size_t)n * DM + j * 512 + lane * 8), w0[j], w1[j]);
-                float myv = 0.f;
-#pragma unroll 1
-                for (int b = 0; b < NB; ++b) { float a = 0.f;
-#pragma unroll
-                    for (int j = 0; j < 4; ++j) { const f32x4 s0 = *(const LAS f32x4*)(sh + b * DM + j * 512 + lane * 8), s1 = *(const LAS f32x4*)(sh + b * DM + j * 512 + lane * 8 + 4);
-                        a += (s0[0] * w0[j][0] + s0[1] * w0[j][1]) + (s0[2] * w0[j][2] + s0[3] * w0[j][3]) + (s1[0] * w1[j][0] + s1[1] * w1[j][1]) + (s1[2] * w1[j][2] + s1[3] * w1[j][3]); }
-                    a = wave_sum(a); if (lane == b) myv = a; }
-                if (lane < NB) cgu[(size_t)lane * (2 * DFF) + n] = myv;
-            }
-            __syncthreads();
-        }
         for (int row = gw; row < MTOT; row += NGW) {
             const float* xr = row < MLAT ? x + (size_t)row * DM : args.in[2] + (size_t)(row - MLAT) * DM;
             const float* mr = mod + (size_t)(row < MLAT ? (row >> 11) : 16) * NMOD;
@@ -671,13 +689,17 @@
     SEAM(8);
     if (IN(9)) {
         pg8::Gemm g{Mg, Wt_out, DM, DM, DM, 0, 0};
-        pg8::EpiMid E{x, mod, args.in[26], out, H2, rowss};
+        pg8::EpiResid E{x, mod + 2 * DM, out};
         pg8::StaticOrder S; S.init(MLAT / 256, 8, 1, G, cb); pg8::gemm_phase(lds, g, S, E);
     }
     SEAM(9);
+    if (IN(10)) {
+        for (int row = gw; row < MLAT; row += NGW) { const float* mr = mod + (size_t)(row >> 11) * NMOD; normmod_row(out + (size_t)row * DM, args.in[26], mr + 3 * DM, mr + 4 * DM, H2 + (size_t)row * DM, lane); }
+    }
+    SEAM(10);
     if (IN(11)) {
         pg8::Gemm g{H2, Wt_fi, DM, DM, DM, 0, 0};
-        pg8::EpiFfnIn E{Hid, rowss, cgu};
+        pg8::EpiFfnIn E{Hid};
         pg8::StaticOrder S; S.init(MLAT / 256, 44, 1, G, cb); pg8::gemm_phase(lds, g, S, E);
     }
     SEAM(11);
@@ -703,7 +725,7 @@
 }
 
 #ifndef SEGMENTS
-#define SEGMENTS 0, 14
+#define SEGMENTS 0, 14, 7, -1
 #endif
 extern "C" void kernel_launch(void* const* d_in, const int* in_sizes, int n_in, void* d_out, int out_size, void* d_ws, size_t ws_size, hipStream_t stream) {
     static int grid = 0;
@@ -722,9 +744,10 @@
     Args a{};
     for (int i = 0; i < 30; ++i) a.in[i] = (const float*)d_in[i];
     a.out = (float*)d_out; a.ws = (unsigned char*)d_ws;
+    (void)hipMemsetAsync((unsigned char*)d_ws + WS_CTR, 0, 256, stream);
     const int segs[] = {SEGMENTS};
-    for (int si = 0; si + 1 < (int)(sizeof(segs) / sizeof(int)); si += 2) {
-        a.ph_lo = segs[si]; a.ph_hi = segs[si + 1];
+    for (int si = 0; si + 2 < (int)(sizeof(segs) / sizeof(int)); si += 3) {
+        a.ph_lo = segs[si]; a.ph_hi = segs[si + 1]; a.seg = si / 3; a.pad = segs[si + 2];
         void* kargs[] = {&a};
         hipError_t e = hipLaunchCooperativeKernel((const void*)fwd_kernel, dim3(grid), dim3(NTHREADS), kargs, LDS_BYTES, stream);
         if (e != hipSuccess) fprintf(stderr, "kernel_launch: cooperative launch failed: %s (grid %d)\n", hipGetErrorString(e), grid);
```
